# Optimization experiments

Hardware: AMD Instinct MI355X
Metric: run time of the kernel (lower is better)

The kernel has to match this reference:

```python
"""Two layers of a bidirectional hybrid encoder trunk with Griffin-style gated parallel token mixers.

Each layer (macaron layout, pre-RMSNorm, plain residual adds):
  x = x + 1/2 * SwiGLU_1(RMSNorm(x))
  h = RMSNorm(x)
  [u_ssm | q | k | v | B | C | xv] = h @ W_in            (one combined input projection)
  y_A = GLU(Re(C . (s_fwd + s_bwd)) + D*u_ssm)           (S5 complex-diagonal SSM, two directional scans)
  y_B = differential attention with rotary (non-causal, 128-query blocks)
  y_C = B * conv3(C * xv)                                (centred depthwise width-3 short conv)
  p_i = y_i @ W_branch[rows_i]                           (each branch to D_MODEL width)
  g   = sigmoid(h @ W_gate + b_gate)                     (one per-channel gate per branch)
  x = x + (g_A*p_A + g_B*p_B + g_C*p_C) @ W_out         (one output projection)
  x = x + 1/2 * SwiGLU_2(RMSNorm(x))
Final RMSNorm after the last layer.

Input x: (BATCH, SEQ, D_MODEL) float32. Output: (BATCH, SEQ, D_MODEL).
"""
import math
import jax, jax.numpy as jnp
from jax import lax
import numpy as np

D_MODEL = 2048
BATCH = 2
SEQ = 4096
DEPTH = 2

D_SSM = D_MODEL // 4
D_ATTN = D_MODEL // 2
D_CONV = D_MODEL // 4
SSM_GROUP = 16
SSM_GROUPS = D_SSM // SSM_GROUP
SSM_STATE = 64
DT_MIN = 0.001
DT_MAX = 0.1
ATTN_HEAD_DIM = 64
ATTN_HEADS = D_ATTN // (2 * ATTN_HEAD_DIM)
ATTN_V_DIM = 2 * ATTN_HEAD_DIM
Q_BLOCK = 128
ROPE_THETA = 10000.0
CONV_WIDTH = 3
D_FF = 5504
N_BRANCH = 3
NORM_EPS = 1e-6
D_IN = D_SSM + 3 * D_ATTN + 3 * D_CONV
SPLITS = tuple(int(s) for s in np.cumsum([D_SSM, D_ATTN, D_ATTN, D_ATTN, D_CONV, D_CONV]))


def rms_norm(x, g):
    xf = x.astype(jnp.float32)
    y = xf * lax.rsqrt(jnp.mean(xf * xf, axis=-1, keepdims=True) + NORM_EPS)
    return (y * g.astype(jnp.float32)).astype(x.dtype)


def swiglu(h, w13, w2):
    a, b = jnp.split(h @ w13, 2, axis=-1)
    return (jax.nn.silu(a) * b) @ w2


def rope_tables(seq_len, dtype):
    pos = jnp.arange(seq_len, dtype=jnp.float32)
    inv = ROPE_THETA ** (-jnp.arange(0, ATTN_HEAD_DIM, 2, dtype=jnp.float32) / ATTN_HEAD_DIM)
    ang = pos[:, None] * inv[None, :]
    return jnp.cos(ang).astype(dtype), jnp.sin(ang).astype(dtype)


def apply_rope(x, cos, sin):
    half = ATTN_HEAD_DIM // 2
    x1, x2 = x[..., :half], x[..., half:]
    c = cos[:, None, None, :]
    s = sin[:, None, None, :]
    return jnp.concatenate([x1 * c - x2 * s, x2 * c + x1 * s], axis=-1)


def _complex_linear_combine(left, right):
    a1r, a1i, b1r, b1i = left
    a2r, a2i, b2r, b2i = right
    ar = a1r * a2r - a1i * a2i
    ai = a1r * a2i + a1i * a2r
    br = a2r * b1r - a2i * b1i + b2r
    bi = a2r * b1i + a2i * b1r + b2i
    return ar, ai, br, bi


def s5_mixer(u, lam_re, lam_im, log_dt, b_re, b_im, c_re, c_im, d_skip, w_glu, b_glu):
    f32 = jnp.float32
    bsz, seq_len, _ = u.shape
    uf = u.astype(f32)
    ug = uf.reshape(bsz, seq_len, SSM_GROUPS, SSM_GROUP)
    bu_re = jnp.einsum('blgh,gnh->blgn', ug, b_re.astype(f32))
    bu_im = jnp.einsum('blgh,gnh->blgn', ug, b_im.astype(f32))
    state_re = jnp.zeros_like(bu_re)
    state_im = jnp.zeros_like(bu_im)
    for direction, rev in ((0, False), (1, True)):
        lr = lam_re[direction].astype(f32)
        li = lam_im[direction].astype(f32)
        dt = jnp.exp(log_dt[direction].astype(f32))[:, None]
        mag = jnp.exp(dt * lr)
        ar = mag * jnp.cos(dt * li)
        ai = mag * jnp.sin(dt * li)
        denom = lr * lr + li * li
        nr = ar - 1.0
        coef_re = (nr * lr + ai * li) / denom
        coef_im = (ai * lr - nr * li) / denom
        bb_re = coef_re * bu_re - coef_im * bu_im
        bb_im = coef_re * bu_im + coef_im * bu_re
        a_re = jnp.broadcast_to(ar, bb_re.shape)
        a_im = jnp.broadcast_to(ai, bb_im.shape)
        _, _, s_re, s_im = lax.associative_scan(
            _complex_linear_combine, (a_re, a_im, bb_re, bb_im), reverse=rev, axis=1)
        state_re = state_re + s_re
        state_im = state_im + s_im
    y = (jnp.einsum('blgn,ghn->blgh', state_re, c_re.astype(f32))
         - jnp.einsum('blgn,ghn->blgh', state_im, c_im.astype(f32)))
    y = y.reshape(bsz, seq_len, D_SSM) + d_skip.astype(f32) * uf
    y = jax.nn.gelu(y)
    y = y * jax.nn.sigmoid(y @ w_glu.astype(f32) + b_glu.astype(f32))
    return y.astype(u.dtype)


def diff_attention(q, k, v, cos, sin, lam_vec, subln_g, lambda_init):
    bsz, seq_len, _ = q.shape
    q = apply_rope(q.reshape(bsz, seq_len, ATTN_HEADS, 2, ATTN_HEAD_DIM), cos, sin)
    k = apply_rope(k.reshape(bsz, seq_len, ATTN_HEADS, 2, ATTN_HEAD_DIM), cos, sin)
    v = v.reshape(bsz, seq_len, ATTN_HEADS, ATTN_V_DIM)
    lv = lam_vec.astype(jnp.float32)
    lam = jnp.exp(jnp.sum(lv[0] * lv[1])) - jnp.exp(jnp.sum(lv[2] * lv[3])) + lambda_init
    scale = ATTN_HEAD_DIM ** -0.5
    n_blocks = seq_len // Q_BLOCK
    qb = q.reshape(bsz, n_blocks, Q_BLOCK, ATTN_HEADS, 2, ATTN_HEAD_DIM).transpose(1, 0, 2, 3, 4, 5)

    def attend_block(q_blk):
        s = jnp.einsum('bqhcd,bkhcd->bhcqk', q_blk, k).astype(jnp.float32) * scale
        p = jax.nn.softmax(s, axis=-1)
        w = p[:, :, 0] - lam * p[:, :, 1]
        return jnp.einsum('bhqk,bkhd->bqhd', w.astype(v.dtype), v)

    o = lax.map(attend_block, qb)
    o = o.transpose(1, 0, 2, 3, 4).reshape(bsz, seq_len, ATTN_HEADS, ATTN_V_DIM)
    o = rms_norm(o, subln_g) * (1.0 - lambda_init)
    return o.reshape(bsz, seq_len, D_ATTN)


def short_conv(bg, cg, xv, conv_w):
    z = cg * xv
    zc = lax.conv_general_dilated(
        z, conv_w[:, None, :].astype(z.dtype), window_strides=(1,),
        padding=((CONV_WIDTH // 2, CONV_WIDTH // 2),),
        dimension_numbers=('NWC', 'WIO', 'NWC'), feature_group_count=D_CONV)
    return bg * zc


def setup_inputs(seed: int = 0) -> dict:
    key = jax.random.key(seed)
    ks = jax.random.split(key, 26)
    f32 = jnp.float32
    nrm = lambda k, shape, s: jax.random.normal(k, shape, f32) * s
    x = jax.random.normal(ks[0], (BATCH, SEQ, D_MODEL), f32)
    norm_w = 1.0 + nrm(ks[1], (DEPTH, 3, D_MODEL), 0.01)
    ffn_w13 = nrm(ks[2], (DEPTH, 2, D_MODEL, 2 * D_FF), D_MODEL ** -0.5)
    ffn_w2 = nrm(ks[3], (DEPTH, 2, D_FF, D_MODEL), D_FF ** -0.5)
    w_in = nrm(ks[4], (DEPTH, D_MODEL, D_IN), D_MODEL ** -0.5)
    s5_lambda_re = -0.5 + nrm(ks[5], (DEPTH, 2, SSM_GROUPS, SSM_STATE), 0.01)
    s5_lambda_im = (math.pi * jnp.arange(SSM_STATE, dtype=f32)
                    + nrm(ks[6], (DEPTH, 2, SSM_GROUPS, SSM_STATE), 0.01))
    s5_log_dt = jax.random.uniform(ks[7], (DEPTH, 2, SSM_GROUPS), f32,
                                   minval=math.log(DT_MIN), maxval=math.log(DT_MAX))
    s5_b_re = nrm(ks[8], (DEPTH, SSM_GROUPS, SSM_STATE, SSM_GROUP), SSM_GROUP ** -0.5)
    s5_b_im = nrm(ks[9], (DEPTH, SSM_GROUPS, SSM_STATE, SSM_GROUP), SSM_GROUP ** -0.5)
    s5_c_re = nrm(ks[10], (DEPTH, SSM_GROUPS, SSM_GROUP, SSM_STATE), SSM_STATE ** -0.5)
    s5_c_im = nrm(ks[11], (DEPTH, SSM_GROUPS, SSM_GROUP, SSM_STATE), SSM_STATE ** -0.5)
    s5_d = nrm(ks[12], (DEPTH, D_SSM), 1.0)
    s5_w_glu = nrm(ks[13], (DEPTH, D_SSM, D_SSM), D_SSM ** -0.5)
    s5_b_glu = nrm(ks[14], (DEPTH, D_SSM), 0.01)
    diff_lambda = nrm(ks[15], (DEPTH, 4, ATTN_HEAD_DIM), 0.1)
    diff_subln = 1.0 + nrm(ks[16], (DEPTH, ATTN_V_DIM), 0.01)
    conv_w = nrm(ks[17], (DEPTH, CONV_WIDTH, D_CONV), CONV_WIDTH ** -0.5)
    w_branch = jnp.concatenate([
        nrm(ks[18], (DEPTH, D_SSM, D_MODEL), D_SSM ** -0.5),
        nrm(ks[19], (DEPTH, D_ATTN, D_MODEL), D_ATTN ** -0.5),
        nrm(ks[20], (DEPTH, D_CONV, D_MODEL), D_CONV ** -0.5)], axis=1)
    w_gate = nrm(ks[21], (DEPTH, D_MODEL, N_BRANCH * D_MODEL), D_MODEL ** -0.5)
    b_gate = nrm(ks[22], (DEPTH, N_BRANCH * D_MODEL), 0.01)
    w_out = nrm(ks[23], (DEPTH, D_MODEL, D_MODEL), D_MODEL ** -0.5)
    final_norm = 1.0 + nrm(ks[24], (D_MODEL,), 0.01)
    return {"x": x, "norm_w": norm_w, "ffn_w13": ffn_w13, "ffn_w2": ffn_w2, "w_in": w_in,
            "s5_lambda_re": s5_lambda_re, "s5_lambda_im": s5_lambda_im, "s5_log_dt": s5_log_dt,
            "s5_b_re": s5_b_re, "s5_b_im": s5_b_im, "s5_c_re": s5_c_re, "s5_c_im": s5_c_im,
            "s5_d": s5_d, "s5_w_glu": s5_w_glu, "s5_b_glu": s5_b_glu,
            "diff_lambda": diff_lambda, "diff_subln": diff_subln, "conv_w": conv_w,
            "w_branch": w_branch, "w_gate": w_gate, "b_gate": b_gate, "w_out": w_out,
            "final_norm": final_norm}


def reference(x, norm_w, ffn_w13, ffn_w2, w_in, s5_lambda_re, s5_lambda_im, s5_log_dt,
              s5_b_re, s5_b_im, s5_c_re, s5_c_im, s5_d, s5_w_glu, s5_b_glu,
              diff_lambda, diff_subln, conv_w, w_branch, w_gate, b_gate, w_out, final_norm):
    bsz, seq_len, _ = x.shape
    cos, sin = rope_tables(seq_len, x.dtype)
    r_a, r_b = D_SSM, D_SSM + D_ATTN
    for l in range(DEPTH):
        lambda_init = 0.8 - 0.6 * math.exp(-0.3 * l)
        x = x + 0.5 * swiglu(rms_norm(x, norm_w[l, 0]), ffn_w13[l, 0], ffn_w2[l, 0])
        h = rms_norm(x, norm_w[l, 1])
        u_ssm, q, k, v, bg, cg, xv = jnp.split(h @ w_in[l], SPLITS, axis=-1)
        y_a = s5_mixer(u_ssm, s5_lambda_re[l], s5_lambda_im[l], s5_log_dt[l],
                       s5_b_re[l], s5_b_im[l], s5_c_re[l], s5_c_im[l],
                       s5_d[l], s5_w_glu[l], s5_b_glu[l])
        y_b = diff_attention(q, k, v, cos, sin, diff_lambda[l], diff_subln[l], lambda_init)
        y_c = short_conv(bg, cg, xv, conv_w[l])
        p_a = y_a @ w_branch[l, :r_a]
        p_b = y_b @ w_branch[l, r_a:r_b]
        p_c = y_c @ w_branch[l, r_b:]
        g = jax.nn.sigmoid(h @ w_gate[l] + b_gate[l]).reshape(bsz, seq_len, N_BRANCH, D_MODEL)
        merged = g[:, :, 0] * p_a + g[:, :, 1] * p_b + g[:, :, 2] * p_c
        x = x + merged @ w_out[l]
        x = x + 0.5 * swiglu(rms_norm(x, norm_w[l, 2]), ffn_w13[l, 1], ffn_w2[l, 1])
    return rms_norm(x, final_norm)
```

## Files before the change

kernel.hip:

```cpp
#include <hip/hip_runtime.h>
#include <hip/hip_cooperative_groups.h>
#include <cstdio>
#include <cmath>
namespace cg = cooperative_groups;

#define LAS __attribute__((address_space(3)))
#define DI __device__ __forceinline__
typedef unsigned short bf16_t;
typedef short bf16x8 __attribute__((ext_vector_type(8)));
typedef short s16x4 __attribute__((ext_vector_type(4)));
typedef float f32x4 __attribute__((ext_vector_type(4)));
typedef float f32x16 __attribute__((ext_vector_type(16)));
typedef unsigned u32x4 __attribute__((ext_vector_type(4)));
typedef unsigned u32x2 __attribute__((ext_vector_type(2)));

constexpr int SEQ = 4096, M = 8192, DM = 2048, DFF = 5504, DSSM = 512, DATT = 1024, DCONV = 512, DIN = 5120, NGATE = 6144, NCOMB = DIN + NGATE, DEPTH = 2;
constexpr int LDS_BYTES = 147456, LDS_MISC = 147456 - 64;
constexpr float C2 = 0.125f * 1.4426950408889634f;

constexpr size_t al256(size_t x) { return (x + 255) & ~(size_t)255; }
constexpr size_t SZ_W13T = (size_t)2 * DFF * DM * 2, SZ_W2T = (size_t)DM * DFF * 2, SZ_WCOMB = (size_t)NCOMB * DM * 2, SZ_WGLU = (size_t)DSSM * DSSM * 2;
constexpr size_t SZ_WBR = (size_t)DM * DM * 2, SZ_WOUT = (size_t)DM * DM * 2;
constexpr size_t WS_W13T = 0;
constexpr size_t WS_W2T = WS_W13T + 4 * SZ_W13T;
constexpr size_t WS_WCOMB = WS_W2T + 4 * SZ_W2T;
constexpr size_t WS_WGLU = WS_WCOMB + 2 * SZ_WCOMB;
constexpr size_t WS_WBR = WS_WGLU + 2 * SZ_WGLU;
constexpr size_t WS_WOUT = WS_WBR + 2 * SZ_WBR;
constexpr size_t WS_ROPE = WS_WOUT + 2 * SZ_WOUT;
constexpr size_t WS_X = WS_ROPE + (size_t)2 * SEQ * 32 * 4;
constexpr size_t WS_H = WS_X + (size_t)M * DM * 4;
constexpr size_t WS_ACT = WS_H + (size_t)M * DM * 2;
constexpr size_t WS_U = WS_ACT + (size_t)M * DFF * 2;
constexpr size_t WS_Q = WS_U + (size_t)M * DSSM * 4;
constexpr size_t WS_K = WS_Q + (size_t)M * DATT * 2;
constexpr size_t WS_V = WS_K + (size_t)M * DATT * 2;
constexpr size_t WS_BG = WS_V + (size_t)M * DATT * 2;
constexpr size_t WS_CG = WS_BG + (size_t)M * DCONV * 2;
constexpr size_t WS_XV = WS_CG + (size_t)M * DCONV * 2;
constexpr size_t WS_GATE = WS_XV + (size_t)M * DCONV * 2;
constexpr size_t WS_YG = WS_GATE + (size_t)M * NGATE * 2;
constexpr size_t WS_YA = WS_YG + (size_t)M * DSSM * 2;
constexpr size_t WS_YB = WS_YA + (size_t)M * DSSM * 2;
constexpr size_t WS_YC = WS_YB + (size_t)M * DATT * 2;
constexpr size_t WS_MF = WS_YC + (size_t)M * DCONV * 2;
constexpr size_t WS_MB = WS_MF + (size_t)M * DM * 4;
constexpr size_t WS_SE = WS_MB + (size_t)M * DM * 2;
constexpr size_t WS_BAR = WS_SE + (size_t)4096 * 256 * 4;
constexpr size_t WS_END = WS_BAR + 16384;

typedef float f32x2_t __attribute__((ext_vector_type(2))); typedef __bf16 bf16x2_t __attribute__((ext_vector_type(2)));
DI unsigned pk2(float lo, float hi) { f32x2_t v = {lo, hi}; bf16x2_t b = __builtin_convertvector(v, bf16x2_t); return __builtin_bit_cast(unsigned, b); }
DI float bflo(unsigned w) { return __uint_as_float(w << 16); }
DI float bfhi(unsigned w) { return __uint_as_float(w & 0xffff0000u); }
DI float wave_sum(float v) {
#pragma unroll
    for (int o = 1; o < 64; o <<= 1) v += __shfl_xor(v, o);
    return v;
}
DI float sigmoidf_(float x) { return __builtin_amdgcn_rcpf(1.0f + __builtin_amdgcn_exp2f(-1.4426950408889634f * x)); }
DI float siluf_(float x) { return x * sigmoidf_(x); }
DI float gelu_tanh(float y) { const float z = 0.7978845608028654f * (y + 0.044715f * y * y * y); const float t = 1.0f - 2.0f / (1.0f + __expf(2.0f * z)); return 0.5f * y * (1.0f + t); }
#define LDS_WAIT() asm volatile("s_waitcnt lgkmcnt(0)" ::: "memory")

namespace pg8 {
constexpr int BM = 256, BK = 64, HALF = 128, HTB = HALF * BK * 2, STAGE_BYTES = 8 * HTB, NXCD = 8, WGM = 8;
DI int lds_byte(int r, int c) { const int st = (r >> 4) * 2 + (c >> 5), rr = r & 15, cc = c & 31, ob = rr * 64 + cc * 2; return st * 1024 + (ob ^ (((ob >> 9) & 1) << 5)); }
DI void stage_rc(int b, int& R, int& C) { const int st = b / 1024, sb = b % 1024, swz = sb ^ (((sb >> 9) & 1) << 5); R = (st >> 1) * 16 + swz / 64; C = (st & 1) * 32 + (swz % 64) / 2; }
DI int perm32(int rho) { const int n = rho >> 4, i = rho & 15; return 8 * (i >> 2) + 4 * n + (i & 3); }
struct Unit { int pm, pn; };
struct Gemm { const bf16_t* A; const bf16_t* Bt; int M, N, K; };
struct StaticOrder {
    int nM, nN, nwg, G, c;
    DI void init(int M_, int N_, int G_, int c_) { nM = M_ / BM; nN = N_ / BM; nwg = nM * nN; G = G_; c = c_; }
    DI bool next(int i, Unit& u) const {
        const long L = (long)i * G + c; if (L >= nwg) return false;
        int wgid = (int)L; { const int q = nwg / NXCD, r = nwg % NXCD, xcd = wgid % NXCD, off = wgid / NXCD; wgid = (xcd < r ? xcd * (q + 1) : r * (q + 1) + (xcd - r) * q) + off; }
        const int nig = WGM * nN, gid = wgid / nig, fm = gid * WGM, gsz = (nM - fm) < WGM ? (nM - fm) : WGM;
        u.pm = fm + ((wgid % nig) % gsz); u.pn = (wgid % nig) / gsz; return true;
    }
};
template <class Epi, bool ALIGN_EPI = true, bool SP2 = true>
DI void gemm_phase(LAS unsigned char* lds, const Gemm g, const StaticOrder& S, const Epi& E) {
    int tid_ = threadIdx.x; asm volatile("" : "+v"(tid_));
    const int tid = tid_, wid = __builtin_amdgcn_readfirstlane(tid >> 6), lane = tid & 63, wr = wid >> 2, wc = wid & 3, fr = lane & 15, fq = lane >> 4;
    const int K = g.K, nt = K / BK;
    unsigned voffA[2], voffB[2];
#pragma unroll
    for (int i = 0; i < 2; ++i) { int R, C; stage_rc(tid * 16 + i * 8192, R, C); const int Rb = Epi::PERM ? ((R & ~31) + perm32(R & 31)) : R;
        voffA[i] = (unsigned)(R * K + C) * 2u; voffB[i] = (unsigned)(Rb * K + C) * 2u; }
    const size_t kstep = (size_t)(BK * 2);
    const size_t hstep = (size_t)HALF * K * 2;
    const size_t tstep = 2 * hstep;
    const unsigned ldsw = (unsigned)wid * 1024u;
    const int aoff = lds_byte(wr * 64 + fr, fq * 8), boff = lds_byte(wc * 32 + fr, fq * 8);
#define PG8_SA(b, h) (((b) * 2 + (h)) * HTB)
#define PG8_SB(b, h) ((4 + (b) * 2 + (h)) * HTB)
#define PG8_STAGE(bufoff, gbase, voff) do { _Pragma("unroll") for (int _i = 0; _i < 2; ++_i) \
        __builtin_amdgcn_global_load_lds((const unsigned*)((const char*)(gbase) + (voff)[_i]), (LAS unsigned*)(lds + (bufoff) + ldsw + _i * 8192), 16, 0, 0); } while (0)
#define PG8_LDA(dst, b, h) do { _Pragma("unroll") for (int m = 0; m < 4; ++m) _Pragma("unroll") for (int k = 0; k < 2; ++k) dst[m][k] = *(const LAS bf16x8*)(lds + PG8_SA(b, h) + aoff + m * 2048 + k * 1024); } while (0)
#define PG8_LDB(dst, b, h) do { _Pragma("unroll") for (int n = 0; n < 2; ++n) _Pragma("unroll") for (int k = 0; k < 2; ++k) dst[n][k] = *(const LAS bf16x8*)(lds + PG8_SB(b, h) + boff + n * 2048 + k * 1024); } while (0)
#define PG8_MMA(ai, bj, At, Bt) do { __builtin_amdgcn_s_setprio(1); _Pragma("unroll") for (int m = 0; m < 4; ++m) _Pragma("unroll") for (int n = 0; n < 2; ++n) _Pragma("unroll") for (int k = 0; k < 2; ++k) \
        acc[ai][bj][m][n] = __builtin_amdgcn_mfma_f32_16x16x32_bf16(Bt[n][k], At[m][k], acc[ai][bj][m][n], 0, 0, 0); __builtin_amdgcn_s_setprio(0); } while (0)
#define PG8_WAIT_V(n) asm volatile("s_waitcnt vmcnt(" #n ")" ::: "memory")
#define PG8_WAIT_L(n) asm volatile("s_waitcnt lgkmcnt(" #n ")" ::: "memory")
#define PG8_BAR __builtin_amdgcn_s_barrier()
#define PG8_SCHED __builtin_amdgcn_sched_barrier(0)
    Unit cur, nxt; int ui = 0;
    if (!S.next(0, cur)) return;
    f32x4 acc[2][2][4][2];
#pragma unroll
    for (int a = 0; a < 2; ++a)
#pragma unroll
        for (int b = 0; b < 2; ++b)
#pragma unroll
            for (int m = 0; m < 4; ++m)
#pragma unroll
                for (int n = 0; n < 2; ++n) acc[a][b][m][n] = (f32x4){0.f, 0.f, 0.f, 0.f};
    bf16x8 At[4][2], B0[2][2], B1[2][2];
    const char* cA = (const char*)g.A + (size_t)cur.pm * tstep; const char* cB = (const char*)g.Bt + (size_t)cur.pn * tstep;
    if constexpr (SP2) {
        PG8_STAGE(PG8_SB(0, 0), cB, voffB); PG8_STAGE(PG8_SB(0, 1), cB + hstep, voffB); PG8_STAGE(PG8_SA(0, 0), cA, voffA); PG8_STAGE(PG8_SA(0, 1), cA + hstep, voffA);
        if (wr == 1) PG8_BAR;
        PG8_WAIT_V(2); PG8_BAR;
        PG8_STAGE(PG8_SB(1, 0), cB + kstep, voffB); PG8_STAGE(PG8_SA(1, 0), cA + kstep, voffA); PG8_STAGE(PG8_SB(1, 1), cB + hstep + kstep, voffB);
        PG8_WAIT_V(6); PG8_BAR;
    } else {
        PG8_STAGE(PG8_SB(0, 0), cB, voffB); PG8_STAGE(PG8_SA(0, 0), cA, voffA); PG8_STAGE(PG8_SB(0, 1), cB + hstep, voffB); PG8_STAGE(PG8_SA(0, 1), cA + hstep, voffA);
        if (wr == 1) PG8_BAR;
        PG8_WAIT_V(4); PG8_BAR;
        PG8_STAGE(PG8_SB(1, 0), cB + kstep, voffB); PG8_STAGE(PG8_SA(1, 0), cA + kstep, voffA); PG8_STAGE(PG8_SB(1, 1), cB + hstep + kstep, voffB);
        PG8_WAIT_V(6); PG8_BAR;
    }
    for (;;) {
        const bool has_next = S.next(ui + 1, nxt);
        const char* nA = has_next ? (const char*)g.A + (size_t)nxt.pm * tstep : cA; const char* nB = has_next ? (const char*)g.Bt + (size_t)nxt.pn * tstep : cB;
        for (int t = 0; t < nt; t += 2) {
            const bool last = (t == nt - 2);
            const char* a1 = cA + (size_t)(t + 1) * kstep;
            const char* a2 = last ? nA : cA + (size_t)(t + 2) * kstep; const char* b2 = last ? nB : cB + (size_t)(t + 2) * kstep;
            const char* a3 = a2 + kstep; const char* b3 = b2 + kstep;
            if constexpr (SP2) {
            PG8_LDB(B0, 0, 0); PG8_LDB(B1, 0, 1); PG8_SCHED; PG8_LDA(At, 0, 0); PG8_STAGE(PG8_SA(1, 1), a1 + hstep, voffA);
            PG8_WAIT_V(8); PG8_WAIT_L(0); PG8_BAR; PG8_MMA(0, 0, At, B0); PG8_MMA(0, 1, At, B1); PG8_BAR; PG8_SCHED;
            PG8_LDA(At, 0, 1); PG8_STAGE(PG8_SB(0, 0), b2, voffB); PG8_STAGE(PG8_SB(0, 1), b2 + hstep, voffB); PG8_STAGE(PG8_SA(0, 0), a2, voffA);
            PG8_WAIT_V(8); PG8_WAIT_L(0); PG8_BAR; PG8_MMA(1, 0, At, B0); PG8_MMA(1, 1, At, B1); PG8_BAR; PG8_SCHED;
            PG8_LDB(B0, 1, 0); PG8_LDB(B1, 1, 1); PG8_SCHED; PG8_LDA(At, 1, 0); PG8_STAGE(PG8_SA(0, 1), a2 + hstep, voffA);
            PG8_WAIT_V(8); PG8_WAIT_L(0); PG8_BAR; PG8_MMA(0, 0, At, B0); PG8_MMA(0, 1, At, B1); PG8_BAR; PG8_SCHED;
            PG8_LDA(At, 1, 1); PG8_STAGE(PG8_SB(1, 0), b3, voffB); PG8_STAGE(PG8_SB(1, 1), b3 + hstep, voffB); PG8_STAGE(PG8_SA(1, 0), a3, voffA);
            PG8_WAIT_V(8); PG8_WAIT_L(0); PG8_BAR; PG8_MMA(1, 0, At, B0); PG8_MMA(1, 1, At, B1); PG8_BAR; PG8_SCHED;
            } else {
            PG8_LDB(B0, 0, 0); PG8_SCHED; PG8_LDA(At, 0, 0); PG8_STAGE(PG8_SA(1, 1), a1 + hstep, voffA);
            PG8_WAIT_L(8); PG8_BAR; PG8_WAIT_L(0); PG8_MMA(0, 0, At, B0); PG8_BAR; PG8_SCHED;
            PG8_LDB(B1, 0, 1); PG8_STAGE(PG8_SB(0, 0), b2, voffB);
            PG8_BAR; PG8_WAIT_L(0); PG8_MMA(0, 1, At, B1); PG8_BAR;
            PG8_LDA(At, 0, 1); PG8_STAGE(PG8_SA(0, 0), a2, voffA);
            PG8_BAR; PG8_WAIT_L(0); PG8_MMA(1, 0, At, B0); PG8_BAR; PG8_SCHED;
            PG8_STAGE(PG8_SB(0, 1), b2 + hstep, voffB);
            PG8_WAIT_V(6); PG8_BAR; PG8_MMA(1, 1, At, B1); PG8_BAR;
            PG8_LDB(B0, 1, 0); PG8_SCHED; PG8_LDA(At, 1, 0); PG8_STAGE(PG8_SA(0, 1), a2 + hstep, voffA);
            PG8_WAIT_L(8); PG8_BAR; PG8_WAIT_L(0); PG8_MMA(0, 0, At, B0); PG8_BAR; PG8_SCHED;
            PG8_LDB(B1, 1, 1); PG8_STAGE(PG8_SB(1, 0), b3, voffB);
            PG8_BAR; PG8_WAIT_L(0); PG8_MMA(0, 1, At, B1); PG8_BAR;
            PG8_LDA(At, 1, 1); PG8_STAGE(PG8_SA(1, 0), a3, voffA);
            PG8_BAR; PG8_WAIT_L(0); PG8_MMA(1, 0, At, B0); PG8_BAR; PG8_SCHED;
            PG8_STAGE(PG8_SB(1, 1), b3 + hstep, voffB);
            PG8_WAIT_V(6); PG8_BAR; PG8_MMA(1, 1, At, B1); PG8_BAR;
            }
        }
        if constexpr (ALIGN_EPI) { if (wr == 0) PG8_BAR; }
        E(acc, cur, wr, wc, fr, fq);
        if (!has_next) break;
#pragma unroll
        for (int a = 0; a < 2; ++a)
#pragma unroll
            for (int b = 0; b < 2; ++b)
#pragma unroll
                for (int m = 0; m < 4; ++m)
#pragma unroll
                    for (int n = 0; n < 2; ++n) acc[a][b][m][n] = (f32x4){0.f, 0.f, 0.f, 0.f};
        cur = nxt; cA = nA; cB = nB; ++ui;
        if constexpr (ALIGN_EPI) { if (wr == 1) PG8_BAR; }
    }
    PG8_WAIT_V(0);
    if constexpr (!ALIGN_EPI) { if (wr == 0) PG8_BAR; }
    PG8_BAR;
#undef PG8_SA
#undef PG8_SB
#undef PG8_STAGE
#undef PG8_LDA
#undef PG8_LDB
#undef PG8_MMA
#undef PG8_WAIT_V
#undef PG8_WAIT_L
#undef PG8_BAR
#undef PG8_SCHED
}
typedef f32x4 Acc[2][2][4][2];

struct EpiSwiglu {
    static constexpr bool PERM = true; bf16_t* O;
    DI void operator()(const Acc& acc, const Unit& u, int wr, int wc, int fr, int fq) const {
        const int row0 = u.pm * BM + wr * 64 + fr, col0 = u.pn * 128 + wc * 32 + 8 * fq;
#pragma unroll
        for (int ai = 0; ai < 2; ++ai)
#pragma unroll
            for (int m = 0; m < 4; ++m) {
                bf16_t* rowp = O + (size_t)(row0 + ai * HALF + m * 16) * DFF + col0;
                const f32x4 a0 = acc[ai][0][m][0], a1 = acc[ai][0][m][1], b0 = acc[ai][1][m][0], b1 = acc[ai][1][m][1];
                float v[8];
#pragma unroll
                for (int e = 0; e < 4; ++e) { v[e] = siluf_(a0[e]) * b0[e]; v[4 + e] = siluf_(a1[e]) * b1[e]; }
                u32x4 w; w.x = pk2(v[0], v[1]); w.y = pk2(v[2], v[3]); w.z = pk2(v[4], v[5]); w.w = pk2(v[6], v[7]);
                *(u32x4*)rowp = w;
            }
    }
};
template <bool SRC_F32> struct EpiResid {
    static constexpr bool PERM = true; const void* src; bf16_t* dst; float scale;
    struct Grp { f32x4 f[4]; u32x4 h[2]; };
    DI void operator()(const Acc& acc, const Unit& u, int wr, int wc, int fr, int fq) const {
        const int row0 = u.pm * BM + wr * 64 + fr, col0 = u.pn * BM + wc * 32 + 8 * fq;
        Grp cur, nxt;
#define ER_LOAD(dstv, g) do { const size_t off_ = (size_t)(row0 + ((g) >> 2) * HALF + ((g) & 3) * 16) * DM + col0; \
        _Pragma("unroll") for (int bj_ = 0; bj_ < 2; ++bj_) { if (SRC_F32) { dstv.f[2 * bj_] = *(const f32x4*)((const float*)src + off_ + bj_ * HALF); dstv.f[2 * bj_ + 1] = *(const f32x4*)((const float*)src + off_ + bj_ * HALF + 4); } \
            else dstv.h[bj_] = *(const u32x4*)((const bf16_t*)src + off_ + bj_ * HALF); } } while (0)
        ER_LOAD(cur, 0);
#pragma unroll
        for (int g = 0; g < 8; ++g) {
            if (g < 7) ER_LOAD(nxt, g + 1);
            const size_t off = (size_t)(row0 + (g >> 2) * HALF + (g & 3) * 16) * DM + col0;
#pragma unroll
            for (int bj = 0; bj < 2; ++bj) { f32x4 s0, s1;
                if (SRC_F32) { s0 = cur.f[2 * bj]; s1 = cur.f[2 * bj + 1]; }
                else { const u32x4 hw = cur.h[bj]; s0 = (f32x4){bflo(hw.x), bfhi(hw.x), bflo(hw.y), bfhi(hw.y)}; s1 = (f32x4){bflo(hw.z), bfhi(hw.z), bflo(hw.w), bfhi(hw.w)}; }
                const f32x4 v0 = s0 + acc[g >> 2][bj][g & 3][0] * scale, v1 = s1 + acc[g >> 2][bj][g & 3][1] * scale;
                u32x4 w; w.x = pk2(v0[0], v0[1]); w.y = pk2(v0[2], v0[3]); w.z = pk2(v1[0], v1[1]); w.w = pk2(v1[2], v1[3]);
                *(u32x4*)(dst + off + bj * HALF) = w; }
            cur = nxt;
        }
#undef ER_LOAD
    }
};
struct EpiInGate {
    static constexpr bool PERM = true;
    unsigned char* ws; const float* bgate;
    DI void operator()(const Acc& acc, const Unit& u, int wr, int wc, int fr, int fq) const {
        const int pn = u.pn, row0 = u.pm * BM + wr * 64 + fr, cl0 = wc * 32 + 8 * fq;
        float* U = (float*)(ws + WS_U); bf16_t* GATE = (bf16_t*)(ws + WS_GATE); const float* COS = (const float*)(ws + WS_ROPE); const float* SIN = COS + SEQ * 32;
        if (pn < 2) {
#pragma unroll
            for (int ai = 0; ai < 2; ++ai)
#pragma unroll
                for (int m = 0; m < 4; ++m) { bf16_t* rowp = (bf16_t*)U + (size_t)(row0 + ai * HALF + m * 16) * DSSM + pn * 256 + cl0;
#pragma unroll
                    for (int bj = 0; bj < 2; ++bj) { const f32x4 v0 = acc[ai][bj][m][0], v1 = acc[ai][bj][m][1];
                        u32x4 w; w.x = pk2(v0[0], v0[1]); w.y = pk2(v0[2], v0[3]); w.z = pk2(v1[0], v1[1]); w.w = pk2(v1[2], v1[3]); *(u32x4*)(rowp + bj * HALF) = w; } }
        } else if (pn < 10) {
            const bool isq = pn < 6; const int tq = isq ? pn - 2 : pn - 6; bf16_t* dst = (bf16_t*)(ws + (isq ? WS_Q : WS_K)); const float sc = isq ? C2 : 1.0f;
            const int hc = 4 * tq + wc, d0 = 8 * fq;
#pragma unroll
            for (int ai = 0; ai < 2; ++ai)
#pragma unroll
                for (int m = 0; m < 4; ++m) { const int row = row0 + ai * HALF + m * 16, pos = row & (SEQ - 1);
                    const f32x4 c0 = *(const f32x4*)(COS + pos * 32 + d0), c1 = *(const f32x4*)(COS + pos * 32 + d0 + 4);
                    const f32x4 s0 = *(const f32x4*)(SIN + pos * 32 + d0), s1 = *(const f32x4*)(SIN + pos * 32 + d0 + 4);
                    const f32x4 x10 = acc[ai][0][m][0], x11 = acc[ai][0][m][1], x20 = acc[ai][1][m][0], x21 = acc[ai][1][m][1];
                    const f32x4 o10 = (x10 * c0 - x20 * s0) * sc, o11 = (x11 * c1 - x21 * s1) * sc, o20 = (x20 * c0 + x10 * s0) * sc, o21 = (x21 * c1 + x11 * s1) * sc;
                    bf16_t* rp = dst + (size_t)row * DATT + hc * 64 + d0;
                    u32x4 w; w.x = pk2(o10[0], o10[1]); w.y = pk2(o10[2], o10[3]); w.z = pk2(o11[0], o11[1]); w.w = pk2(o11[2], o11[3]); *(u32x4*)rp = w;
                    w.x = pk2(o20[0], o20[1]); w.y = pk2(o20[2], o20[3]); w.z = pk2(o21[0], o21[1]); w.w = pk2(o21[2], o21[3]); *(u32x4*)(rp + 32) = w; }
        } else if (pn < 20) {
            bf16_t* dst; int pitch, colt;
            if (pn < 14) { dst = (bf16_t*)(ws + WS_V); pitch = DATT; colt = (pn - 10) * 256; }
            else { const int which = (pn - 14) >> 1; dst = (bf16_t*)(ws + WS_BG + (size_t)which * (WS_CG - WS_BG)); pitch = DCONV; colt = ((pn - 14) & 1) * 256; }
#pragma unroll
            for (int ai = 0; ai < 2; ++ai)
#pragma unroll
                for (int m = 0; m < 4; ++m) { bf16_t* rp = dst + (size_t)(row0 + ai * HALF + m * 16) * pitch + colt + cl0;
#pragma unroll
                    for (int bj = 0; bj < 2; ++bj) { const f32x4 v0 = acc[ai][bj][m][0], v1 = acc[ai][bj][m][1];
                        u32x4 w; w.x = pk2(v0[0], v0[1]); w.y = pk2(v0[2], v0[3]); w.z = pk2(v1[0], v1[1]); w.w = pk2(v1[2], v1[3]); *(u32x4*)(rp + bj * HALF) = w; } }
        } else {
            const int gc0 = (pn - 20) * 256 + cl0;
            f32x4 bv[2][2];
#pragma unroll
            for (int bj = 0; bj < 2; ++bj)
#pragma unroll
                for (int n = 0; n < 2; ++n) bv[bj][n] = *(const f32x4*)(bgate + gc0 + bj * HALF + 4 * n);
#pragma unroll
            for (int ai = 0; ai < 2; ++ai)
#pragma unroll
                for (int m = 0; m < 4; ++m) { unsigned char* rp = (unsigned char*)GATE + (size_t)(row0 + ai * HALF + m * 16) * NGATE + gc0;
#pragma unroll
                    for (int bj = 0; bj < 2; ++bj) { const f32x4 v0 = acc[ai][bj][m][0] + bv[bj][0], v1 = acc[ai][bj][m][1] + bv[bj][1];
                        u32x2 w;
                        w.x = (unsigned)(sigmoidf_(v0[0]) * 255.0f + 0.5f) | ((unsigned)(sigmoidf_(v0[1]) * 255.0f + 0.5f) << 8) | ((unsigned)(sigmoidf_(v0[2]) * 255.0f + 0.5f) << 16) | ((unsigned)(sigmoidf_(v0[3]) * 255.0f + 0.5f) << 24);
                        w.y = (unsigned)(sigmoidf_(v1[0]) * 255.0f + 0.5f) | ((unsigned)(sigmoidf_(v1[1]) * 255.0f + 0.5f) << 8) | ((unsigned)(sigmoidf_(v1[2]) * 255.0f + 0.5f) << 16) | ((unsigned)(sigmoidf_(v1[3]) * 255.0f + 0.5f) << 24);
                        *(u32x2*)(rp + bj * HALF) = w; } }
        }
    }
};
struct EpiGLU {
    static constexpr bool PERM = true; const bf16_t* YG; bf16_t* YA; const float* bias;
    DI void operator()(const Acc& acc, const Unit& u, int wr, int wc, int fr, int fq) const {
        const int row0 = u.pm * BM + wr * 64 + fr, col0 = u.pn * BM + wc * 32 + 8 * fq;
        f32x4 bv[2][2];
#pragma unroll
        for (int bj = 0; bj < 2; ++bj) { bv[bj][0] = *(const f32x4*)(bias + col0 + bj * HALF); bv[bj][1] = *(const f32x4*)(bias + col0 + bj * HALF + 4); }
        u32x4 cur[2], nxt[2];
#define EG_LOAD(dstv, g) do { const size_t off_ = (size_t)(row0 + ((g) >> 2) * HALF + ((g) & 3) * 16) * DSSM + col0; dstv[0] = *(const u32x4*)(YG + off_); dstv[1] = *(const u32x4*)(YG + off_ + HALF); } while (0)
        EG_LOAD(cur, 0);
#pragma unroll
        for (int g = 0; g < 8; ++g) {
            if (g < 7) EG_LOAD(nxt, g + 1);
            const size_t off = (size_t)(row0 + (g >> 2) * HALF + (g & 3) * 16) * DSSM + col0;
#pragma unroll
            for (int bj = 0; bj < 2; ++bj) { const u32x4 y = cur[bj];
                const f32x4 v0 = acc[g >> 2][bj][g & 3][0] + bv[bj][0], v1 = acc[g >> 2][bj][g & 3][1] + bv[bj][1];
                u32x4 w; w.x = pk2(bflo(y.x) * sigmoidf_(v0[0]), bfhi(y.x) * sigmoidf_(v0[1])); w.y = pk2(bflo(y.y) * sigmoidf_(v0[2]), bfhi(y.y) * sigmoidf_(v0[3]));
                w.z = pk2(bflo(y.z) * sigmoidf_(v1[0]), bfhi(y.z) * sigmoidf_(v1[1])); w.w = pk2(bflo(y.w) * sigmoidf_(v1[2]), bfhi(y.w) * sigmoidf_(v1[3]));
                *(u32x4*)(YA + off + bj * HALF) = w; }
            cur[0] = nxt[0]; cur[1] = nxt[1];
        }
#undef EG_LOAD
    }
};
template <int IDX> struct EpiBranch {
    static constexpr bool PERM = true; const bf16_t* GATE; float* MF; bf16_t* MB;
    DI void operator()(const Acc& acc, const Unit& u, int wr, int wc, int fr, int fq) const {
        const int row0 = u.pm * BM + wr * 64 + fr, col0 = u.pn * BM + wc * 32 + 8 * fq;
        u32x2 gcur[2], gnxt[2]; u32x4 mcur[2], mnxt[2];
#define EB_LOAD(gd, md, g) do { const int row_ = row0 + ((g) >> 2) * HALF + ((g) & 3) * 16; \
        _Pragma("unroll") for (int bj_ = 0; bj_ < 2; ++bj_) { gd[bj_] = *(const u32x2*)((const unsigned char*)GATE + (size_t)row_ * NGATE + IDX * DM + col0 + bj_ * HALF); \
            if (IDX > 0) md[bj_] = *(const u32x4*)(MB + (size_t)row_ * DM + col0 + bj_ * HALF); } } while (0)
        EB_LOAD(gcur, mcur, 0);
#pragma unroll
        for (int g = 0; g < 8; ++g) {
            if (g < 7) EB_LOAD(gnxt, mnxt, g + 1);
            const int row = row0 + (g >> 2) * HALF + (g & 3) * 16;
#pragma unroll
            for (int bj = 0; bj < 2; ++bj) { const int col = col0 + bj * HALF; const u32x2 gw = gcur[bj]; constexpr float I255 = 1.0f / 255.0f;
                f32x4 v0 = acc[g >> 2][bj][g & 3][0] * I255, v1 = acc[g >> 2][bj][g & 3][1] * I255;
                v0[0] *= (float)(gw.x & 255u); v0[1] *= (float)((gw.x >> 8) & 255u); v0[2] *= (float)((gw.x >> 16) & 255u); v0[3] *= (float)(gw.x >> 24);
                v1[0] *= (float)(gw.y & 255u); v1[1] *= (float)((gw.y >> 8) & 255u); v1[2] *= (float)((gw.y >> 16) & 255u); v1[3] *= (float)(gw.y >> 24);
                if (IDX > 0) { const u32x4 pm_ = mcur[bj];
                    v0[0] += bflo(pm_.x); v0[1] += bfhi(pm_.x); v0[2] += bflo(pm_.y); v0[3] += bfhi(pm_.y);
                    v1[0] += bflo(pm_.z); v1[1] += bfhi(pm_.z); v1[2] += bflo(pm_.w); v1[3] += bfhi(pm_.w); }
                u32x4 w; w.x = pk2(v0[0], v0[1]); w.y = pk2(v0[2], v0[3]); w.z = pk2(v1[0], v1[1]); w.w = pk2(v1[2], v1[3]);
                *(u32x4*)(MB + (size_t)row * DM + col) = w; }
            gcur[0] = gnxt[0]; gcur[1] = gnxt[1];
            if (IDX > 0) { mcur[0] = mnxt[0]; mcur[1] = mnxt[1]; }
        }
#undef EB_LOAD
    }
};
}

DI void transpose_item(const float* W, int ldw, int K, bf16_t* WT, LAS float* scr, int k0, int nsrc0, int ndst0, int lane) {
#pragma unroll 8
    for (int i = 0; i < 32; ++i) { const int kk = 2 * i + (lane >> 5); scr[kk * 33 + (lane & 31)] = W[(size_t)(k0 + kk) * ldw + nsrc0 + (lane & 31)]; }
    LDS_WAIT();
    const int c = lane & 7;
#pragma unroll
    for (int j = 0; j < 4; ++j) { const int n = (lane >> 3) + 8 * j; const LAS float* s = scr + (8 * c) * 33 + n;
        u32x4 o; o.x = pk2(s[0 * 33], s[1 * 33]); o.y = pk2(s[2 * 33], s[3 * 33]); o.z = pk2(s[4 * 33], s[5 * 33]); o.w = pk2(s[6 * 33], s[7 * 33]);
        *(u32x4*)(WT + (size_t)(ndst0 + n) * K + k0 + 8 * c) = o; }
    LDS_WAIT();
}
DI void conv_matrix(const float* W, int ldw, int K, int Ndst, bf16_t* WT, int kind, int gw, int NGW, LAS float* scr, int lane) {
    const int nblk = Ndst / 32, nitems = (K / 64) * nblk;
    for (int it = gw; it < nitems; it += NGW) {
        const int kb = it / nblk, nb = it - kb * nblk, n = 32 * nb; int src = n;
        if (kind == 1) { const int pn = n >> 8, r = n & 255; src = (r < 128) ? 128 * pn + r : DFF + 128 * pn + (r - 128); }
        else if (kind == 2) { if (n >= 512 && n < 2560) { const int n1 = n - 512, t = n1 >> 8, r = n1 & 255, half = r >> 7, i = r & 127, hcl = i >> 5; src = 512 + 256 * t + 64 * hcl + 32 * half; } }
        transpose_item(W, ldw, K, WT, scr, 64 * kb, src, n, lane);
    }
}

template <bool OUT_F32>
DI void norm_rows(const float* X, const float* g, void* out, int gw, int NGW, int lane) {
    for (int m = gw; m < M; m += NGW) {
        const f32x4* xr = (const f32x4*)(X + (size_t)m * DM) + lane;
        f32x4 v[8]; float s = 0.f;
#pragma unroll
        for (int j = 0; j < 8; ++j) { v[j] = xr[64 * j]; s += (v[j][0] * v[j][0] + v[j][1] * v[j][1]) + (v[j][2] * v[j][2] + v[j][3] * v[j][3]); }
        f32x4 gvv[8];
#pragma unroll
        for (int j = 0; j < 8; ++j) gvv[j] = ((const f32x4*)g)[64 * j + lane];
        const float r = 1.0f / sqrtf(wave_sum(s) * (1.0f / DM) + 1e-6f);
#pragma unroll
        for (int j = 0; j < 8; ++j) { const f32x4 o = v[j] * r * gvv[j];
            if (OUT_F32) ((f32x4*)((float*)out + (size_t)m * DM))[64 * j + lane] = o;
            else { u32x2 w; w.x = pk2(o[0], o[1]); w.y = pk2(o[2], o[3]); ((u32x2*)((bf16_t*)out + (size_t)m * DM))[64 * j + lane] = w; } }
    }
}

template <bool OUT_F32>
DI void norm_rows_b(const bf16_t* X, const float* g, void* out, int gw, int NGW, int lane) {
    for (int m = gw; m < M; m += NGW) {
        const u32x4* xr = (const u32x4*)(X + (size_t)m * DM) + lane;
        u32x4 w[4]; float s = 0.f;
#pragma unroll
        for (int j = 0; j < 4; ++j) w[j] = xr[64 * j];
        f32x4 gv[4][2];
#pragma unroll
        for (int j = 0; j < 4; ++j) { gv[j][0] = ((const f32x4*)g)[2 * (64 * j + lane)]; gv[j][1] = ((const f32x4*)g)[2 * (64 * j + lane) + 1]; }
        f32x4 v[4][2];
#pragma unroll
        for (int j = 0; j < 4; ++j) { v[j][0] = (f32x4){bflo(w[j].x), bfhi(w[j].x), bflo(w[j].y), bfhi(w[j].y)}; v[j][1] = (f32x4){bflo(w[j].z), bfhi(w[j].z), bflo(w[j].w), bfhi(w[j].w)};
#pragma unroll
            for (int q = 0; q < 2; ++q) s += (v[j][q][0] * v[j][q][0] + v[j][q][1] * v[j][q][1]) + (v[j][q][2] * v[j][q][2] + v[j][q][3] * v[j][q][3]); }
        const float r = 1.0f / sqrtf(wave_sum(s) * (1.0f / DM) + 1e-6f);
#pragma unroll
        for (int j = 0; j < 4; ++j) { const f32x4 o0 = v[j][0] * r * gv[j][0], o1 = v[j][1] * r * gv[j][1];
            if (OUT_F32) { f32x4* op = (f32x4*)((float*)out + (size_t)m * DM) + 2 * (64 * j + lane); op[0] = o0; op[1] = o1; }
            else { u32x4 ow; ow.x = pk2(o0[0], o0[1]); ow.y = pk2(o0[2], o0[3]); ow.z = pk2(o1[0], o1[1]); ow.w = pk2(o1[2], o1[3]); ((u32x4*)((bf16_t*)out + (size_t)m * DM))[64 * j + lane] = ow; } }
    }
}

constexpr int KP = 272, VP = 288, ATT_STAGE = 64 * KP + 64 * VP, ATT_X = 2 * ATT_STAGE;
static_assert(ATT_X + 65536 <= LDS_BYTES, "attention LDS");
#define MFMA32(a, b, c) __builtin_amdgcn_mfma_f32_32x32x16_bf16((a), (b), (c), 0, 0, 0)
typedef short v4i16_t __attribute__((ext_vector_type(4)));
DI s16x4 vtr(const LAS unsigned char* p) { return __builtin_bit_cast(s16x4, __builtin_amdgcn_ds_read_tr16_b64_v4i16((LAS v4i16_t*)p)); }

template <bool QK, bool PV>
DI void att_step(int t, LAS unsigned char* lds, const bf16_t* kg, const bf16_t* vg, int srow, int sch, int r, int h, int c, int voff0,
                 const bf16x8 (&qf)[4], f32x16 (&O)[4], bf16x8 (&pf)[4], float& mrun, float& lrun) {
    const LAS unsigned char* kbase = lds + (t & 1) * (64 * KP);
    const LAS unsigned char* vbase = lds + 2 * 64 * KP + ((t - 1) & 1) * (64 * VP);
    u32x4 kr[2], vr[2];
    const bool ldk = QK && (t + 1 < 64);
    if (ldk) {
#pragma unroll
        for (int i = 0; i < 2; ++i) kr[i] = *(const u32x4*)(kg + (size_t)((t + 1) * 64 + i * 32) * DATT);
    }
    if (QK) {
#pragma unroll
        for (int i = 0; i < 2; ++i) vr[i] = *(const u32x4*)(vg + (size_t)(t * 64 + i * 32) * DATT);
    }
    f32x16 S[2]; bf16x8 pfn[4]; s16x4 vA[4][2], vB[4][2];
#define VFRAG_LOAD(dstv, dt_) do { _Pragma("unroll") for (int kk_ = 0; kk_ < 4; ++kk_) { \
        const LAS unsigned char* vp_ = vbase + voff0 + (16 * kk_) * VP + 64 * (dt_); dstv[kk_][0] = vtr(vp_); dstv[kk_][1] = vtr(vp_ + 8 * VP); } } while (0)
#define PV_MMA(srcv, dt_) do { _Pragma("unroll") for (int kk_ = 0; kk_ < 4; ++kk_) { \
        const bf16x8 vf_ = __builtin_shufflevector(srcv[kk_][0], srcv[kk_][1], 0, 1, 2, 3, 4, 5, 6, 7); O[dt_] = MFMA32(vf_, pf[kk_], O[dt_]); } } while (0)
    if (QK) {
        bf16x8 kf[2][4];
#pragma unroll
        for (int kti = 0; kti < 2; ++kti)
#pragma unroll
            for (int ks = 0; ks < 4; ++ks) kf[kti][ks] = *(const LAS bf16x8*)(kbase + (32 * kti + r) * KP + c * 128 + (16 * ks + 8 * h) * 2);
        if (PV) VFRAG_LOAD(vA, 0);
        __builtin_amdgcn_sched_barrier(0);
#pragma unroll
        for (int kti = 0; kti < 2; ++kti)
#pragma unroll
            for (int ks = 0; ks < 4; ++ks) { if (ks == 0) { f32x16 z; _Pragma("unroll") for (int i = 0; i < 16; ++i) z[i] = 0.f; S[kti] = MFMA32(kf[kti][ks], qf[ks], z); } else S[kti] = MFMA32(kf[kti][ks], qf[ks], S[kti]); }
        float tm0 = fmaxf(fmaxf(S[0][0], S[0][1]), S[0][2]), tm1 = fmaxf(fmaxf(S[1][0], S[1][1]), S[1][2]);
#pragma unroll
        for (int i = 3; i < 15; i += 2) { tm0 = fmaxf(fmaxf(tm0, S[0][i]), S[0][i + 1]); tm1 = fmaxf(fmaxf(tm1, S[1][i]), S[1][i + 1]); }
        float tmax = fmaxf(fmaxf(tm0, tm1), fmaxf(S[0][15], S[1][15]));
        if (!PV || __builtin_amdgcn_ballot_w64(tmax > mrun + 8.0f) != 0ull) {
            tmax = fmaxf(tmax, __shfl_xor(tmax, 32));
            const float mnew = !PV ? tmax : fmaxf(tmax, mrun);
            const float alpha = !PV ? 1.0f : __builtin_amdgcn_exp2f(mrun - mnew);
            mrun = mnew; lrun *= alpha;
            if (PV) {
#pragma unroll
                for (int dt = 0; dt < 4; ++dt)
#pragma unroll
                    for (int i = 0; i < 16; ++i) O[dt][i] *= alpha;
#pragma unroll
                for (int kk = 0; kk < 4; ++kk) { u32x4 w = __builtin_bit_cast(u32x4, pf[kk]);
                    w.x = pk2(bflo(w.x) * alpha, bfhi(w.x) * alpha); w.y = pk2(bflo(w.y) * alpha, bfhi(w.y) * alpha); w.z = pk2(bflo(w.z) * alpha, bfhi(w.z) * alpha); w.w = pk2(bflo(w.w) * alpha, bfhi(w.w) * alpha);
                    pf[kk] = __builtin_bit_cast(bf16x8, w); }
            }
        }
        __builtin_amdgcn_sched_barrier(0);
    } else {
        VFRAG_LOAD(vA, 0);
    }
    if (PV) VFRAG_LOAD(vB, 1);
    if (QK) {
        f32x2_t ls2 = {0.f, 0.f};
#pragma unroll
        for (int kti = 0; kti < 2; ++kti)
#pragma unroll
            for (int i = 0; i < 16; i += 2) { f32x2_t p2; p2.x = __builtin_amdgcn_exp2f(S[kti][i] - mrun); p2.y = __builtin_amdgcn_exp2f(S[kti][i + 1] - mrun); S[kti][i] = p2.x; S[kti][i + 1] = p2.y; ls2 += p2; }
        lrun += ls2.x + ls2.y;
#pragma unroll
        for (int kk = 0; kk < 4; ++kk) { const int kti = kk >> 1, s = kk & 1; u32x4 w; w.x = pk2(S[kti][8 * s + 0], S[kti][8 * s + 1]); w.y = pk2(S[kti][8 * s + 2], S[kti][8 * s + 3]);
            w.z = pk2(S[kti][8 * s + 4], S[kti][8 * s + 5]); w.w = pk2(S[kti][8 * s + 6], S[kti][8 * s + 7]); pfn[kk] = __builtin_bit_cast(bf16x8, w); }
    }
    if (PV) {
        PV_MMA(vA, 0); VFRAG_LOAD(vA, 2); PV_MMA(vB, 1); VFRAG_LOAD(vB, 3); PV_MMA(vA, 2); PV_MMA(vB, 3);
    }
#ifdef ATT_INTERLEAVE
    if (QK && PV) {
        __builtin_amdgcn_sched_group_barrier(0x100, 8, 0);
#pragma unroll
        for (int gi = 0; gi < 16; ++gi) { __builtin_amdgcn_sched_group_barrier(0x008, 1, 0); __builtin_amdgcn_sched_group_barrier(0x402, 6, 0); if (gi == 1 || gi == 5) __builtin_amdgcn_sched_group_barrier(0x100, 8, 0); }
    }
#endif
    __builtin_amdgcn_sched_barrier(0);
    if (QK) {
#pragma unroll
        for (int kk = 0; kk < 4; ++kk) pf[kk] = pfn[kk];
        LAS unsigned char* nk = lds + ((t + 1) & 1) * (64 * KP); LAS unsigned char* nv = lds + 2 * 64 * KP + (t & 1) * (64 * VP);
        if (ldk) {
#pragma unroll
            for (int i = 0; i < 2; ++i) *(LAS u32x4*)(nk + (srow + 32 * i) * KP + sch * 16) = kr[i];
        }
#pragma unroll
        for (int i = 0; i < 2; ++i) *(LAS u32x4*)(nv + (srow + 32 * i) * VP + sch * 16) = vr[i];
    }
    __syncthreads();
#undef VFRAG_LOAD
#undef PV_MMA
}

DI void attn_phase(LAS unsigned char* lds, const bf16_t* Q, const bf16_t* K, const bf16_t* V, bf16_t* YB, const float* lamvec, const float* subln, float lambda_init, int vcu, int G) {
    int tid_ = threadIdx.x; asm volatile("" : "+v"(tid_));
    const int tid = tid_, lane = tid & 63, wave = __builtin_amdgcn_readfirstlane(tid >> 6), r = lane & 31, h = lane >> 5, qs = wave & 3, c = wave >> 2;
    const float lam = __expf(wave_sum(lamvec[lane] * lamvec[64 + lane])) - __expf(wave_sum(lamvec[128 + lane] * lamvec[192 + lane])) + lambda_init;
    const int srow = tid >> 4, sch = tid & 15;
    const int tq = (lane & 15) >> 2, tp = lane & 3, blk = (lane >> 4) & 1;
    for (int item = vcu; item < 512; item += G) {
        const int pair = item >> 5, qb = item & 31, b = pair >> 3, hd = pair & 7;
        const int rowq = b * SEQ + qb * 128 + qs * 32 + r;
        bf16x8 qf[4];
#pragma unroll
        for (int ks = 0; ks < 4; ++ks) qf[ks] = *(const bf16x8*)(Q + (size_t)rowq * DATT + hd * 128 + c * 64 + 16 * ks + 8 * h);
        f32x16 O[4];
#pragma unroll
        for (int dt = 0; dt < 4; ++dt)
#pragma unroll
            for (int i = 0; i < 16; ++i) O[dt][i] = 0.f;
        float mrun = 0.f, lrun = 0.f;
        const bf16_t* kg = K + (size_t)(b * SEQ + srow) * DATT + hd * 128 + sch * 8;
        const bf16_t* vg = V + (size_t)(b * SEQ + srow) * DATT + hd * 128 + sch * 8;
        u32x4 kr[2], vr[2];
#pragma unroll
        for (int i = 0; i < 2; ++i) kr[i] = *(const u32x4*)(kg + (size_t)(i * 32) * DATT);
#pragma unroll
        for (int i = 0; i < 2; ++i) *(LAS u32x4*)(lds + (srow + 32 * i) * KP + sch * 16) = kr[i];
        __syncthreads();
        bf16x8 pf[4];
#pragma unroll
        for (int i = 0; i < 4; ++i) pf[i] = (bf16x8){0, 0, 0, 0, 0, 0, 0, 0};
        const int voff0 = (4 * h + tq) * VP + (16 * blk) * 2 + 8 * tp;
        att_step<true, false>(0, lds, kg, vg, srow, sch, r, h, c, voff0, qf, O, pf, mrun, lrun);
        for (int t = 1; t < 64; ++t) att_step<true, true>(t, lds, kg, vg, srow, sch, r, h, c, voff0, qf, O, pf, mrun, lrun);
        att_step<false, true>(64, lds, kg, vg, srow, sch, r, h, c, voff0, qf, O, pf, mrun, lrun);
        const float ltot = lrun + __shfl_xor(lrun, 32), inv = 1.0f / ltot;
        LAS float* X = (LAS float*)(lds + ATT_X + qs * 16384);
        if (c == 1) { const float sc = lam * inv;
#pragma unroll
            for (int dt = 0; dt < 4; ++dt)
#pragma unroll
                for (int i = 0; i < 16; ++i) X[(dt * 16 + i) * 64 + lane] = O[dt][i] * sc; }
        __syncthreads();
        if (c == 0) {
            float ss = 0.f;
#pragma unroll
            for (int dt = 0; dt < 4; ++dt)
#pragma unroll
                for (int i = 0; i < 16; ++i) { const float o = O[dt][i] * inv - X[(dt * 16 + i) * 64 + lane]; O[dt][i] = o; ss += o * o; }
            ss += __shfl_xor(ss, 32);
            const float rn = (1.0f / sqrtf(ss * (1.0f / 128.0f) + 1e-6f)) * (1.0f - lambda_init);
            bf16_t* op = YB + (size_t)rowq * DATT + hd * 128;
#pragma unroll
            for (int dt = 0; dt < 4; ++dt)
#pragma unroll
                for (int g4 = 0; g4 < 4; ++g4) { const int d = 32 * dt + 8 * g4 + 4 * h; const f32x4 gv = *(const f32x4*)(subln + d);
                    u32x2 w; w.x = pk2(O[dt][4 * g4 + 0] * rn * gv[0], O[dt][4 * g4 + 1] * rn * gv[1]); w.y = pk2(O[dt][4 * g4 + 2] * rn * gv[2], O[dt][4 * g4 + 3] * rn * gv[3]);
                    *(u32x2*)(op + d) = w; }
        }
        __syncthreads();
    }
}

constexpr int S5_WAVE_LDS = 12800, S5_SP = 132;
struct S5Par { float ar, ai, cr, ci; };
DI S5Par s5_par(const float* lre, const float* lim, const float* ldt, int dir, int g, int n) {
    const float dt = expf(ldt[dir * 32 + g]), lr = lre[(dir * 32 + g) * 64 + n], li = lim[(dir * 32 + g) * 64 + n];
    const float mag = expf(dt * lr); S5Par p; p.ar = mag * cosf(dt * li); p.ai = mag * sinf(dt * li);
    const float den = lr * lr + li * li, nr = p.ar - 1.0f; p.cr = (nr * lr + p.ai * li) / den; p.ci = (p.ai * lr - nr * li) / den; return p;
}
DI void s5_load_u(LAS float* us, const float* U, int b, int g, int c, int lane) {
    const u32x4* up = (const u32x4*)((const bf16_t*)U + (size_t)(b * SEQ + c * 64 + lane) * DSSM + g * 16);
#pragma unroll
    for (int j = 0; j < 2; ++j) { const u32x4 w = up[j];
        *(LAS f32x4*)(us + lane * 16 + 8 * j) = (f32x4){bflo(w.x), bfhi(w.x), bflo(w.y), bfhi(w.y)}; *(LAS f32x4*)(us + lane * 16 + 8 * j + 4) = (f32x4){bflo(w.z), bfhi(w.z), bflo(w.w), bfhi(w.w)}; }
    LDS_WAIT(); __builtin_amdgcn_wave_barrier();
}
DI void s5_bu(const LAS float* us, int t, const float (&Bre)[16], const float (&Bim)[16], float& bur, float& bui) {
    float r0 = 0.f, r1 = 0.f, i0 = 0.f, i1 = 0.f;
#pragma unroll
    for (int j = 0; j < 4; ++j) { const f32x4 u = *(const LAS f32x4*)(us + t * 16 + 4 * j);
        r0 += u[0] * Bre[4 * j + 0]; r1 += u[1] * Bre[4 * j + 1]; r0 += u[2] * Bre[4 * j + 2]; r1 += u[3] * Bre[4 * j + 3];
        i0 += u[0] * Bim[4 * j + 0]; i1 += u[1] * Bim[4 * j + 1]; i0 += u[2] * Bim[4 * j + 2]; i1 += u[3] * Bim[4 * j + 3]; }
    bur = r0 + r1; bui = i0 + i1;
}
struct URow { f32x4 v[4]; };
DI URow s5_ldu(const LAS float* us, int t) { URow u;
#pragma unroll
    for (int j = 0; j < 4; ++j) u.v[j] = *(const LAS f32x4*)(us + t * 16 + 4 * j);
    return u; }
DI void s5_bu_r(const URow& u, const float (&Bre)[16], const float (&Bim)[16], float& bur, float& bui) {
    float r0 = 0.f, r1 = 0.f, i0 = 0.f, i1 = 0.f;
#pragma unroll
    for (int j = 0; j < 4; ++j) {
        r0 += u.v[j][0] * Bre[4 * j + 0]; r1 += u.v[j][1] * Bre[4 * j + 1]; r0 += u.v[j][2] * Bre[4 * j + 2]; r1 += u.v[j][3] * Bre[4 * j + 3];
        i0 += u.v[j][0] * Bim[4 * j + 0]; i1 += u.v[j][1] * Bim[4 * j + 1]; i0 += u.v[j][2] * Bim[4 * j + 2]; i1 += u.v[j][3] * Bim[4 * j + 3]; }
    bur = r0 + r1; bui = i0 + i1;
}
DI void s5_pass1(LAS unsigned char* lds, const float* U, float* SE, const float* lre, const float* lim, const float* ldt, const float* bre, const float* bim, int gw, int NGW) {
    int tid_ = threadIdx.x; asm volatile("" : "+v"(tid_));
    const int lane = tid_ & 63, wave = __builtin_amdgcn_readfirstlane(tid_ >> 6);
    LAS float* us = (LAS float*)(lds + wave * S5_WAVE_LDS);
    for (int item = gw; item < 4096; item += NGW) {
        const int c = item & 63, bg = item >> 6, g = bg & 31, b = bg >> 5;
        const S5Par pf = s5_par(lre, lim, ldt, 0, g, lane), pb = s5_par(lre, lim, ldt, 1, g, lane);
        float Bre[16], Bim[16];
#pragma unroll
        for (int j = 0; j < 4; ++j) { const f32x4 a = *(const f32x4*)(bre + (size_t)(g * 64 + lane) * 16 + 4 * j), bb = *(const f32x4*)(bim + (size_t)(g * 64 + lane) * 16 + 4 * j);
#pragma unroll
            for (int e = 0; e < 4; ++e) { Bre[4 * j + e] = a[e]; Bim[4 * j + e] = bb[e]; } }
        s5_load_u(us, U, b, g, c, lane);
        float efr = 0.f, efi = 0.f, ebr = 0.f, ebi = 0.f, pwr = 1.f, pwi = 0.f;
#pragma unroll 4
        for (int t = 0; t < 64; ++t) {
            float bur, bui; s5_bu(us, t, Bre, Bim, bur, bui);
            const float fr_ = pf.cr * bur - pf.ci * bui, fi_ = pf.cr * bui + pf.ci * bur;
            const float nfr = pf.ar * efr - pf.ai * efi + fr_, nfi = pf.ar * efi + pf.ai * efr + fi_; efr = nfr; efi = nfi;
            const float br_ = pb.cr * bur - pb.ci * bui, bi_ = pb.cr * bui + pb.ci * bur;
            ebr += pwr * br_ - pwi * bi_; ebi += pwr * bi_ + pwi * br_;
            const float npr = pwr * pb.ar - pwi * pb.ai, npi = pwr * pb.ai + pwi * pb.ar; pwr = npr; pwi = npi;
        }
        float* se = SE + (size_t)item * 256 + lane; se[0] = efr; se[64] = efi; se[128] = ebr; se[192] = ebi;
        __builtin_amdgcn_wave_barrier();
    }
}
DI void s5_pass2(LAS unsigned char* lds, const float* U, const float* SE, bf16_t* YG, const float* lre, const float* lim, const float* ldt, const float* bre, const float* bim,
                 const float* cre, const float* cim, const float* dsk, int gw, int NGW) {
    int tid_ = threadIdx.x; asm volatile("" : "+v"(tid_));
    const int lane = tid_ & 63, wave = __builtin_amdgcn_readfirstlane(tid_ >> 6), l15 = lane & 15, l4 = lane >> 4;
    LAS float* us = (LAS float*)(lds + wave * S5_WAVE_LDS); LAS float* Ss = us + 1024;
    for (int item = gw; item < 4096; item += NGW) {
        const int c = item & 63, bg = item >> 6, g = bg & 31, b = bg >> 5;
        const S5Par pf = s5_par(lre, lim, ldt, 0, g, lane), pb = s5_par(lre, lim, ldt, 1, g, lane);
        float Bre[16], Bim[16], Cm[32];
#pragma unroll
        for (int j = 0; j < 4; ++j) { const f32x4 a = *(const f32x4*)(bre + (size_t)(g * 64 + lane) * 16 + 4 * j), bb = *(const f32x4*)(bim + (size_t)(g * 64 + lane) * 16 + 4 * j);
#pragma unroll
            for (int e = 0; e < 4; ++e) { Bre[4 * j + e] = a[e]; Bim[4 * j + e] = bb[e]; } }
#pragma unroll
        for (int m = 0; m < 16; ++m) { Cm[m] = cre[(size_t)(g * 16 + l15) * 64 + 4 * m + l4]; Cm[16 + m] = -cim[(size_t)(g * 16 + l15) * 64 + 4 * m + l4]; }
        s5_load_u(us, U, b, g, c, lane);
        float afr = pf.ar, afi = pf.ai, abr = pb.ar, abi = pb.ai;
#pragma unroll
        for (int i = 0; i < 6; ++i) { const float x = afr * afr - afi * afi, y = 2.f * afr * afi; afr = x; afi = y; const float z = abr * abr - abi * abi, w = 2.f * abr * abi; abr = z; abi = w; }
        float sfr = 0.f, sfi = 0.f, sbr = 0.f, sbi = 0.f;
        const float* seb = SE + (size_t)(bg * 64) * 256 + lane;
#pragma unroll 1
        for (int c8 = 0; c8 < 64; c8 += 8) {
            float er[8], ei[8], br[8], bi[8];
#pragma unroll
            for (int j = 0; j < 8; ++j) { er[j] = seb[(size_t)(c8 + j) * 256]; ei[j] = seb[(size_t)(c8 + j) * 256 + 64]; br[j] = seb[(size_t)(63 - c8 - j) * 256 + 128]; bi[j] = seb[(size_t)(63 - c8 - j) * 256 + 192]; }
#pragma unroll
            for (int j = 0; j < 8; ++j) {
                if (c8 + j < c) { const float x = afr * sfr - afi * sfi + er[j], y = afr * sfi + afi * sfr + ei[j]; sfr = x; sfi = y; }
                if (63 - c8 - j > c) { const float x = abr * sbr - abi * sbi + br[j], y = abr * sbi + abi * sbr + bi[j]; sbr = x; sbi = y; }
            }
        }
        f32x4 Y[4];
#pragma unroll
        for (int s = 0; s < 4; ++s) Y[s] = (f32x4){0.f, 0.f, 0.f, 0.f};
#pragma unroll
        for (int sub = 0; sub < 4; ++sub) {
            URow ucur = s5_ldu(us, 16 * sub);
#pragma unroll 4
            for (int tt = 0; tt < 16; ++tt) {
                const URow unxt = s5_ldu(us, (16 * sub + tt + 1) & 63);
                float bur, bui; s5_bu_r(ucur, Bre, Bim, bur, bui); ucur = unxt;
                const float fr_ = pf.cr * bur - pf.ci * bui, fi_ = pf.cr * bui + pf.ci * bur;
                const float x = pf.ar * sfr - pf.ai * sfi + fr_, y = pf.ar * sfi + pf.ai * sfr + fi_; sfr = x; sfi = y;
                Ss[tt * S5_SP + lane] = sfr; Ss[tt * S5_SP + 64 + lane] = sfi;
            }
            LDS_WAIT(); __builtin_amdgcn_wave_barrier();
#pragma unroll
            for (int m = 0; m < 32; ++m) { const float bv = Ss[l15 * S5_SP + 4 * m + l4]; Y[sub] = __builtin_amdgcn_mfma_f32_16x16x4f32(Cm[m], bv, Y[sub], 0, 0, 0); }
            LDS_WAIT(); __builtin_amdgcn_wave_barrier();
        }
#pragma unroll
        for (int sub = 3; sub >= 0; --sub) {
            URow ucur = s5_ldu(us, 16 * sub + 15);
#pragma unroll 4
            for (int tt = 15; tt >= 0; --tt) {
                const URow unxt = s5_ldu(us, (16 * sub + tt - 1) & 63);
                float bur, bui; s5_bu_r(ucur, Bre, Bim, bur, bui); ucur = unxt;
                const float br_ = pb.cr * bur - pb.ci * bui, bi_ = pb.cr * bui + pb.ci * bur;
                const float x = pb.ar * sbr - pb.ai * sbi + br_, y = pb.ar * sbi + pb.ai * sbr + bi_; sbr = x; sbi = y;
                Ss[tt * S5_SP + lane] = sbr; Ss[tt * S5_SP + 64 + lane] = sbi;
            }
            LDS_WAIT(); __builtin_amdgcn_wave_barrier();
#pragma unroll
            for (int m = 0; m < 32; ++m) { const float bv = Ss[l15 * S5_SP + 4 * m + l4]; Y[sub] = __builtin_amdgcn_mfma_f32_16x16x4f32(Cm[m], bv, Y[sub], 0, 0, 0); }
            LDS_WAIT(); __builtin_amdgcn_wave_barrier();
        }
        const f32x4 dv = *(const f32x4*)(dsk + g * 16 + 4 * l4);
#pragma unroll
        for (int sub = 0; sub < 4; ++sub) { const int t = 16 * sub + l15; const f32x4 uv = *(const LAS f32x4*)(us + t * 16 + 4 * l4);
            float y[4];
#pragma unroll
            for (int v = 0; v < 4; ++v) y[v] = gelu_tanh(Y[sub][v] + dv[v] * uv[v]);
            u32x2 w; w.x = pk2(y[0], y[1]); w.y = pk2(y[2], y[3]);
            *(u32x2*)(YG + (size_t)(b * SEQ + c * 64 + t) * DSSM + g * 16 + 4 * l4) = w; }
        LDS_WAIT(); __builtin_amdgcn_wave_barrier();
    }
}

DI void conv_phase(const bf16_t* BG, const bf16_t* CG, const bf16_t* XV, const float* cw, bf16_t* YC, int gt, int NT) {
    for (int idx = gt; idx < M * 64; idx += NT) {
        const int row = idx >> 6, ch = (idx & 63) * 8, t = row & (SEQ - 1);
        const size_t o = (size_t)row * DCONV + ch;
        const u32x4 zero = {0u, 0u, 0u, 0u};
        const u32x4 c1 = *(const u32x4*)(CG + o), x1 = *(const u32x4*)(XV + o), bgv = *(const u32x4*)(BG + o);
        const u32x4 c0 = t > 0 ? *(const u32x4*)(CG + o - DCONV) : zero, x0 = t > 0 ? *(const u32x4*)(XV + o - DCONV) : zero;
        const u32x4 c2 = t < SEQ - 1 ? *(const u32x4*)(CG + o + DCONV) : zero, x2 = t < SEQ - 1 ? *(const u32x4*)(XV + o + DCONV) : zero;
        float y[8];
#pragma unroll
        for (int j = 0; j < 4; ++j) {
            const float w0a = cw[ch + 2 * j], w0b = cw[ch + 2 * j + 1], w1a = cw[DCONV + ch + 2 * j], w1b = cw[DCONV + ch + 2 * j + 1], w2a = cw[2 * DCONV + ch + 2 * j], w2b = cw[2 * DCONV + ch + 2 * j + 1];
            y[2 * j] = bflo(bgv[j]) * (w0a * bflo(c0[j]) * bflo(x0[j]) + w1a * bflo(c1[j]) * bflo(x1[j]) + w2a * bflo(c2[j]) * bflo(x2[j]));
            y[2 * j + 1] = bfhi(bgv[j]) * (w0b * bfhi(c0[j]) * bfhi(x0[j]) + w1b * bfhi(c1[j]) * bfhi(x1[j]) + w2b * bfhi(c2[j]) * bfhi(x2[j]));
        }
        u32x4 w; w.x = pk2(y[0], y[1]); w.y = pk2(y[2], y[3]); w.z = pk2(y[4], y[5]); w.w = pk2(y[6], y[7]);
        *(u32x4*)(YC + o) = w;
    }
}

#define XB_TMO      128
#define XB_XCNT(j)  (256  + 64 * (j))
#define XB_XSUB(j)  (1280 + 64 * (j))
#define XB_XGEN(j)  (2304 + 64 * (j))
#define XB_TOP      3328
#define XB_TOPGEN   3392
#define XCD_BAR_WORDS 3456
#define XB_SPIN_CAP (1u << 18)
DI unsigned xb_ld(unsigned* p)              { return __hip_atomic_load(p, __ATOMIC_RELAXED, __HIP_MEMORY_SCOPE_AGENT); }
DI unsigned xb_add(unsigned* p, unsigned v) { return __hip_atomic_fetch_add(p, v, __ATOMIC_RELAXED, __HIP_MEMORY_SCOPE_AGENT); }
DI unsigned xb_xcc_id() { return (unsigned)__builtin_amdgcn_s_getreg((3 << 11) | 20) & 0xFu; }
#define XB_SPIN(cond, bar) do { unsigned _sp = 0; while (cond) { __builtin_amdgcn_s_sleep(1); \
    if ((++_sp & 255u) == 0u) { if (xb_ld(&(bar)[XB_TMO])) break; if (_sp > XB_SPIN_CAP) { atomicAdd(&(bar)[XB_TMO], 1u); break; } } } } while (0)
struct XcdBarrier { unsigned* bar; unsigned x; volatile LAS unsigned* st; };
DI XcdBarrier xcd_barrier_post(unsigned* bar, volatile LAS unsigned* st) {
    XcdBarrier b; b.bar = bar; b.x = xb_xcc_id(); b.st = st;
    if (threadIdx.x == 0) (void)xb_add(&bar[XB_XCNT(b.x)], 1u);
    return b;
}
DI void xcd_barrier_complete(unsigned* bar, unsigned x, unsigned& nloc, unsigned& nx) {
    const unsigned G = gridDim.x * gridDim.y * gridDim.z;
    unsigned sum, cnt, mine, sp = 0u;
    for (;;) {
        sum = 0u; cnt = 0u; mine = 0u;
#pragma unroll
        for (unsigned j = 0; j < 16; ++j) { const unsigned c = xb_ld(&bar[XB_XCNT(j)]); sum += c; cnt += (c > 0u) ? 1u : 0u; mine = (j == x) ? c : mine; }
        if (sum == G) break;
        __builtin_amdgcn_s_sleep(1);
        if ((++sp & 255u) == 0u) { if (xb_ld(&bar[XB_TMO])) break; if (sp > XB_SPIN_CAP) { atomicAdd(&bar[XB_TMO], 1u); break; } }
    }
    nloc = mine > 0u ? mine : 1u; nx = cnt > 0u ? cnt : 1u;
}
DI void xcd_barrier(const XcdBarrier& b) {
    asm volatile("s_waitcnt vmcnt(0)" ::: "memory");
    __syncthreads();
    if (threadIdx.x == 0) {
        unsigned* bar = b.bar;
        __builtin_amdgcn_s_waitcnt(0);
        unsigned nloc = b.st[0], nx = b.st[1];
        if (nloc == 0u) { xcd_barrier_complete(bar, b.x, nloc, nx); b.st[0] = nloc; b.st[1] = nx; }
        const unsigned old = xb_add(&bar[XB_XSUB(b.x)], 1u);
        const unsigned gen = old / nloc;
        if (old + 1u == (gen + 1u) * nloc) {
            __builtin_amdgcn_fence(__ATOMIC_RELEASE, "agent");
            asm volatile("s_waitcnt vmcnt(0)" ::: "memory");
            const unsigned og = xb_add(&bar[XB_TOP], 1u);
            const unsigned tg = og / nx;
            if (og + 1u == (tg + 1u) * nx) xb_add(&bar[XB_TOPGEN], 1u);
            else XB_SPIN(xb_ld(&bar[XB_TOPGEN]) == tg, bar);
            __builtin_amdgcn_fence(__ATOMIC_ACQUIRE, "agent");
            xb_add(&bar[XB_XGEN(b.x)], 1u);
            asm volatile("s_waitcnt vmcnt(0)" ::: "memory");
        } else {
            XB_SPIN(xb_ld(&bar[XB_XGEN(b.x)]) == gen, bar);
            __builtin_amdgcn_fence(__ATOMIC_ACQUIRE, "agent");
            asm volatile("s_waitcnt vmcnt(0)" ::: "memory");
        }
    }
    __syncthreads();
}

#ifndef REP_PREP
#define REP_PREP 1
#endif
#ifndef REP_NORM
#define REP_NORM 1
#endif
#ifndef REP_ATT
#define REP_ATT 1
#endif
#ifndef REP_S5
#define REP_S5 1
#endif
#ifndef REP_SYNC
#define REP_SYNC 1
#endif
#define GSYNC() do { for (int rs_ = 0; rs_ < REP_SYNC; ++rs_) xcd_barrier(xbar); } while (0)
struct Params { const float* in[23]; float* out; unsigned char* ws; };
template <int OFF> DI unsigned long long karg_u64() { unsigned long long v; auto ka = __builtin_amdgcn_kernarg_segment_ptr();
    asm volatile("s_load_dwordx2 %0, %1, %2\n\ts_waitcnt lgkmcnt(0)" : "=s"(v) : "s"(ka), "n"(OFF) : "memory"); return v; }
#define ARG_IN(i) ((const float*)(const __attribute__((address_space(1))) float*)karg_u64<8 * (i)>())
#define ARG_OUT() ((float*)(__attribute__((address_space(1))) float*)karg_u64<8 * 23>())
#define ARG_WS() ((unsigned char*)(__attribute__((address_space(1))) unsigned char*)karg_u64<8 * 24>())

__global__ void __launch_bounds__(512, 2) fwd_megakernel(Params p) {
    extern __shared__ __attribute__((aligned(16))) unsigned char lds_raw[];
    LAS unsigned char* lds = (LAS unsigned char*)lds_raw;
    cg::grid_group grid = cg::this_grid();
    const int G = gridDim.x, bid = blockIdx.x;
    if (threadIdx.x < 16) ((LAS unsigned*)(lds + LDS_MISC))[threadIdx.x] = 0u;
    if (bid == 0) { unsigned* bw = (unsigned*)(ARG_WS() + WS_BAR); for (int i = threadIdx.x; i < XCD_BAR_WORDS; i += 512) bw[i] = 0u; }
    __syncthreads();
#define IDS() int tidk = threadIdx.x; asm volatile("" : "+v"(tidk)); const int lane = tidk & 63, wave = __builtin_amdgcn_readfirstlane(tidk >> 6); \
    const int gw = bid * 8 + wave, NGW = G * 8, gt = bid * 512 + tidk, NT = G * 512; (void)lane; (void)gw; (void)NGW; (void)gt; (void)NT

    for (int rep_ = 0; rep_ < REP_PREP; ++rep_) {
        IDS(); unsigned char* ws = ARG_WS();
        LAS float* scr = (LAS float*)(lds + wave * 16384);
        { const float* w13 = ARG_IN(2); for (int i = 0; i < 4; ++i) conv_matrix(w13 + (size_t)i * DM * 2 * DFF, 2 * DFF, DM, 2 * DFF, (bf16_t*)(ws + WS_W13T + i * SZ_W13T), 1, gw, NGW, scr, lane); }
        { const float* w2 = ARG_IN(3); for (int i = 0; i < 4; ++i) conv_matrix(w2 + (size_t)i * DFF * DM, DM, DFF, DM, (bf16_t*)(ws + WS_W2T + i * SZ_W2T), 0, gw, NGW, scr, lane); }
        for (int l = 0; l < 2; ++l) {
            bf16_t* wc = (bf16_t*)(ws + WS_WCOMB + l * SZ_WCOMB);
            conv_matrix(ARG_IN(4) + (size_t)l * DM * DIN, DIN, DM, DIN, wc, 2, gw, NGW, scr, lane);
            conv_matrix(ARG_IN(19) + (size_t)l * DM * NGATE, NGATE, DM, NGATE, wc + (size_t)DIN * DM, 0, gw, NGW, scr, lane);
            conv_matrix(ARG_IN(13) + (size_t)l * DSSM * DSSM, DSSM, DSSM, DSSM, (bf16_t*)(ws + WS_WGLU + l * SZ_WGLU), 0, gw, NGW, scr, lane);
            bf16_t* wb = (bf16_t*)(ws + WS_WBR + l * SZ_WBR); const float* wbs = ARG_IN(18) + (size_t)l * DM * DM;
            conv_matrix(wbs, DM, DSSM, DM, wb, 0, gw, NGW, scr, lane);
            conv_matrix(wbs + (size_t)DSSM * DM, DM, DATT, DM, wb + (size_t)DM * DSSM, 0, gw, NGW, scr, lane);
            conv_matrix(wbs + (size_t)(DSSM + DATT) * DM, DM, DCONV, DM, wb + (size_t)DM * (DSSM + DATT), 0, gw, NGW, scr, lane);
            conv_matrix(ARG_IN(21) + (size_t)l * DM * DM, DM, DM, DM, (bf16_t*)(ws + WS_WOUT + l * SZ_WOUT), 0, gw, NGW, scr, lane);
        }
        float* COS = (float*)(ws + WS_ROPE); float* SIN = COS + SEQ * 32;
        for (int idx = gt; idx < SEQ * 32; idx += NT) { const int pos = idx >> 5, d = idx & 31; const float inv = powf(10000.0f, -(float)(2 * d) / 64.0f); const float ang = (float)pos * inv; COS[idx] = cosf(ang); SIN[idx] = sinf(ang); }
    }
    grid.sync();
    XcdBarrier xbar = xcd_barrier_post((unsigned*)(ARG_WS() + WS_BAR), (volatile LAS unsigned*)(lds + LDS_MISC));

    for (int l = 0; l < DEPTH; ++l) {
        { IDS(); unsigned char* ws = ARG_WS();
          if (l == 0) norm_rows<false>(ARG_IN(0), ARG_IN(1) + (size_t)(l * 3 + 0) * DM, ws + WS_H, gw, NGW, lane);
          else norm_rows_b<false>((const bf16_t*)(ws + WS_X), ARG_IN(1) + (size_t)(l * 3 + 0) * DM, ws + WS_H, gw, NGW, lane); }
        GSYNC();
        { unsigned char* ws = ARG_WS(); pg8::Gemm g{(const bf16_t*)(ws + WS_H), (const bf16_t*)(ws + WS_W13T + (size_t)(l * 2 + 0) * SZ_W13T), M, 2 * DFF, DM}; pg8::StaticOrder S; S.init(M, 2 * DFF, G, bid);
          pg8::EpiSwiglu E{(bf16_t*)(ws + WS_ACT)}; pg8::gemm_phase(lds, g, S, E); }
        GSYNC();
        { unsigned char* ws = ARG_WS();
          pg8::Gemm g{(const bf16_t*)(ws + WS_ACT), (const bf16_t*)(ws + WS_W2T + (size_t)(l * 2 + 0) * SZ_W2T), M, DM, DFF}; pg8::StaticOrder S; S.init(M, DM, G, bid);
          if (l == 0) { pg8::EpiResid<true> E{(const void*)ARG_IN(0), (bf16_t*)(ws + WS_X), 0.5f}; pg8::gemm_phase(lds, g, S, E); }
          else { pg8::EpiResid<false> E{(const void*)(ws + WS_X), (bf16_t*)(ws + WS_X), 0.5f}; pg8::gemm_phase(lds, g, S, E); } }
        GSYNC();
        for (int rep_ = 0; rep_ < REP_NORM; ++rep_) { IDS(); unsigned char* ws = ARG_WS(); norm_rows_b<false>((const bf16_t*)(ws + WS_X), ARG_IN(1) + (size_t)(l * 3 + 1) * DM, ws + WS_H, gw, NGW, lane); }
        GSYNC();
        { unsigned char* ws = ARG_WS(); pg8::Gemm g{(const bf16_t*)(ws + WS_H), (const bf16_t*)(ws + WS_WCOMB + (size_t)l * SZ_WCOMB), M, NCOMB, DM}; pg8::StaticOrder S; S.init(M, NCOMB, G, bid);
          pg8::EpiInGate E{ws, ARG_IN(20) + (size_t)l * NGATE};
          pg8::gemm_phase(lds, g, S, E); }
        GSYNC();
        for (int rep_ = 0; rep_ < REP_S5; ++rep_) { IDS(); unsigned char* ws = ARG_WS();
          s5_pass1(lds, (const float*)(ws + WS_U), (float*)(ws + WS_SE), ARG_IN(5) + (size_t)l * 4096, ARG_IN(6) + (size_t)l * 4096, ARG_IN(7) + (size_t)l * 64,
                   ARG_IN(8) + (size_t)l * 32768, ARG_IN(9) + (size_t)l * 32768, gw, NGW);
          conv_phase((const bf16_t*)(ws + WS_BG), (const bf16_t*)(ws + WS_CG), (const bf16_t*)(ws + WS_XV), ARG_IN(17) + (size_t)l * 3 * DCONV, (bf16_t*)(ws + WS_YC), gt, NT); }
        GSYNC();
        for (int rep_ = 0; rep_ < REP_ATT; ++rep_) { unsigned char* ws = ARG_WS(); const float lambda_init = 0.8f - 0.6f * expf(-0.3f * (float)l);
          const int vcu = (G % 8 == 0) ? (bid % 8) * (G / 8) + bid / 8 : bid;
          attn_phase(lds, (const bf16_t*)(ws + WS_Q), (const bf16_t*)(ws + WS_K), (const bf16_t*)(ws + WS_V), (bf16_t*)(ws + WS_YB), ARG_IN(15) + (size_t)l * 256, ARG_IN(16) + (size_t)l * 128, lambda_init, vcu, G); }
        for (int rep_ = 0; rep_ < REP_S5; ++rep_) { IDS(); unsigned char* ws = ARG_WS();
          s5_pass2(lds, (const float*)(ws + WS_U), (const float*)(ws + WS_SE), (bf16_t*)(ws + WS_YG), ARG_IN(5) + (size_t)l * 4096, ARG_IN(6) + (size_t)l * 4096, ARG_IN(7) + (size_t)l * 64,
                   ARG_IN(8) + (size_t)l * 32768, ARG_IN(9) + (size_t)l * 32768, ARG_IN(10) + (size_t)l * 32768, ARG_IN(11) + (size_t)l * 32768, ARG_IN(12) + (size_t)l * DSSM, gw, NGW); }
        GSYNC();
        { unsigned char* ws = ARG_WS(); pg8::Gemm g{(const bf16_t*)(ws + WS_YG), (const bf16_t*)(ws + WS_WGLU + (size_t)l * SZ_WGLU), M, DSSM, DSSM}; pg8::StaticOrder S; S.init(M, DSSM, G, bid);
          pg8::EpiGLU E{(const bf16_t*)(ws + WS_YG), (bf16_t*)(ws + WS_YA), ARG_IN(14) + (size_t)l * DSSM}; pg8::gemm_phase(lds, g, S, E); }
        GSYNC();
        { unsigned char* ws = ARG_WS(); const bf16_t* wb = (const bf16_t*)(ws + WS_WBR + (size_t)l * SZ_WBR); pg8::StaticOrder S; S.init(M, DM, G, bid);
          pg8::Gemm g{(const bf16_t*)(ws + WS_YA), wb, M, DM, DSSM}; pg8::EpiBranch<0> E{(const bf16_t*)(ws + WS_GATE), (float*)(ws + WS_MF), (bf16_t*)(ws + WS_MB)}; pg8::gemm_phase(lds, g, S, E); }
        { unsigned char* ws = ARG_WS(); const bf16_t* wb = (const bf16_t*)(ws + WS_WBR + (size_t)l * SZ_WBR); pg8::StaticOrder S; S.init(M, DM, G, bid);
          pg8::Gemm g{(const bf16_t*)(ws + WS_YB), wb + (size_t)DM * DSSM, M, DM, DATT}; pg8::EpiBranch<1> E{(const bf16_t*)(ws + WS_GATE), (float*)(ws + WS_MF), (bf16_t*)(ws + WS_MB)}; pg8::gemm_phase(lds, g, S, E); }
        { unsigned char* ws = ARG_WS(); const bf16_t* wb = (const bf16_t*)(ws + WS_WBR + (size_t)l * SZ_WBR); pg8::StaticOrder S; S.init(M, DM, G, bid);
          pg8::Gemm g{(const bf16_t*)(ws + WS_YC), wb + (size_t)DM * (DSSM + DATT), M, DM, DCONV}; pg8::EpiBranch<2> E{(const bf16_t*)(ws + WS_GATE), (float*)(ws + WS_MF), (bf16_t*)(ws + WS_MB)}; pg8::gemm_phase(lds, g, S, E); }
        GSYNC();
        { unsigned char* ws = ARG_WS(); pg8::Gemm g{(const bf16_t*)(ws + WS_MB), (const bf16_t*)(ws + WS_WOUT + (size_t)l * SZ_WOUT), M, DM, DM}; pg8::StaticOrder S; S.init(M, DM, G, bid);
          pg8::EpiResid<false> E{(const void*)(ws + WS_X), (bf16_t*)(ws + WS_X), 1.0f}; pg8::gemm_phase(lds, g, S, E); }
        GSYNC();
        for (int rep_ = 0; rep_ < REP_NORM; ++rep_) { IDS(); unsigned char* ws = ARG_WS(); norm_rows_b<false>((const bf16_t*)(ws + WS_X), ARG_IN(1) + (size_t)(l * 3 + 2) * DM, ws + WS_H, gw, NGW, lane); }
        GSYNC();
        { unsigned char* ws = ARG_WS(); pg8::Gemm g{(const bf16_t*)(ws + WS_H), (const bf16_t*)(ws + WS_W13T + (size_t)(l * 2 + 1) * SZ_W13T), M, 2 * DFF, DM}; pg8::StaticOrder S; S.init(M, 2 * DFF, G, bid);
          pg8::EpiSwiglu E{(bf16_t*)(ws + WS_ACT)}; pg8::gemm_phase(lds, g, S, E); }
        GSYNC();
        { unsigned char* ws = ARG_WS(); pg8::Gemm g{(const bf16_t*)(ws + WS_ACT), (const bf16_t*)(ws + WS_W2T + (size_t)(l * 2 + 1) * SZ_W2T), M, DM, DFF}; pg8::StaticOrder S; S.init(M, DM, G, bid);
          pg8::EpiResid<false> E{(const void*)(ws + WS_X), (bf16_t*)(ws + WS_X), 0.5f}; pg8::gemm_phase(lds, g, S, E); }
        GSYNC();
    }
    for (int rep_ = 0; rep_ < REP_NORM; ++rep_) { IDS(); unsigned char* ws = ARG_WS(); norm_rows_b<true>((const bf16_t*)(ws + WS_X), ARG_IN(22), ARG_OUT(), gw, NGW, lane); }
}

extern "C" void kernel_launch(void* const* d_in, const int* in_sizes, int n_in, void* d_out, int out_size, void* d_ws, size_t ws_size, hipStream_t stream) {
    static int grid_blocks = 0;
    if (!grid_blocks) {
        if (n_in != 23 || out_size != M * DM || ws_size < WS_END) { fprintf(stderr, "kernel_launch: unexpected problem (n_in %d out %d ws %zu need %zu)\n", n_in, out_size, ws_size, (size_t)WS_END); grid_blocks = -1; return; }
        int dev = 0, cus = 0, per_cu = 0;
        (void)hipGetDevice(&dev);
        (void)hipDeviceGetAttribute(&cus, hipDeviceAttributeMultiprocessorCount, dev);
        (void)hipFuncSetAttribute((const void*)fwd_megakernel, hipFuncAttributeMaxDynamicSharedMemorySize, LDS_BYTES);
        (void)hipOccupancyMaxActiveBlocksPerMultiprocessor(&per_cu, (const void*)fwd_megakernel, 512, LDS_BYTES);
        if (per_cu < 1) per_cu = 1;
        grid_blocks = cus * per_cu;
    }
    if (grid_blocks < 0) return;
    Params p{};
    for (int i = 0; i < 23; ++i) p.in[i] = (const float*)d_in[i];
    p.out = (float*)d_out; p.ws = (unsigned char*)d_ws;
    void* args[] = {&p};
    hipError_t e = hipLaunchCooperativeKernel((void*)fwd_megakernel, dim3(grid_blocks), dim3(512), args, LDS_BYTES, stream);
    if (e != hipSuccess) fprintf(stderr, "cooperative launch failed: %s (grid %d)\n", hipGetErrorString(e), grid_blocks);
}
```

Baseline: 3.963 ms.

## Fuse three gated branch GEMMs into one K-segmented GEMM with accumulator rescaling

The SSM, attention and conv branch outputs now go into one contiguous DM-wide buffer, and the three branch weight slices become one matrix. The three separate branch GEMMs are replaced by one GEMM whose scheduler walks the K segments of each output tile in turn. Between segments the accumulator is rescaled by ratios of the 8-bit gates, so the gated sum is built in registers and written once. This removes the float merge-buffer read-modify-write and two extra passes over the output tiles. The cost is extra numerical error: gate ratios are clamped to avoid division by zero, so zero-valued gates are replaced by small nonzero values.

```diff
diff --git a/kernel.hip b/kernel.hip
--- a/kernel.hip
+++ b/kernel.hip
@@ -68,7 +68,7 @@
 DI int lds_byte(int r, int c) { const int st = (r >> 4) * 2 + (c >> 5), rr = r & 15, cc = c & 31, ob = rr * 64 + cc * 2; return st * 1024 + (ob ^ (((ob >> 9) & 1) << 5)); }
 DI void stage_rc(int b, int& R, int& C) { const int st = b / 1024, sb = b % 1024, swz = sb ^ (((sb >> 9) & 1) << 5); R = (st >> 1) * 16 + swz / 64; C = (st & 1) * 32 + (swz % 64) / 2; }
 DI int perm32(int rho) { const int n = rho >> 4, i = rho & 15; return 8 * (i >> 2) + 4 * n + (i & 3); }
-struct Unit { int pm, pn; };
+struct Unit { int pm, pn, koff, nt, seg; };
 struct Gemm { const bf16_t* A; const bf16_t* Bt; int M, N, K; };
 struct StaticOrder {
     int nM, nN, nwg, G, c;
@@ -77,11 +77,14 @@
         const long L = (long)i * G + c; if (L >= nwg) return false;
         int wgid = (int)L; { const int q = nwg / NXCD, r = nwg % NXCD, xcd = wgid % NXCD, off = wgid / NXCD; wgid = (xcd < r ? xcd * (q + 1) : r * (q + 1) + (xcd - r) * q) + off; }
         const int nig = WGM * nN, gid = wgid / nig, fm = gid * WGM, gsz = (nM - fm) < WGM ? (nM - fm) : WGM;
-        u.pm = fm + ((wgid % nig) % gsz); u.pn = (wgid % nig) / gsz; return true;
+        u.pm = fm + ((wgid % nig) % gsz); u.pn = (wgid % nig) / gsz; u.koff = 0; u.nt = 0; u.seg = 0; return true;
     }
 };
-template <class Epi, bool ALIGN_EPI = true, bool SP2 = true>
-DI void gemm_phase(LAS unsigned char* lds, const Gemm g, const StaticOrder& S, const Epi& E) {
+struct BranchOrder { StaticOrder base;
+    DI bool next(int i, Unit& u) const { if (!base.next(i / 3, u)) return false; const int sg = i % 3; u.seg = sg; u.koff = sg == 0 ? 0 : (sg == 1 ? DSSM : DSSM + DATT); u.nt = sg == 1 ? DATT / BK : DSSM / BK; return true; }
+};
+template <class Epi, class Sched = StaticOrder, bool ALIGN_EPI = true, bool SP2 = true>
+DI void gemm_phase(LAS unsigned char* lds, const Gemm g, const Sched& S, const Epi& E) {
     int tid_ = threadIdx.x; asm volatile("" : "+v"(tid_));
     const int tid = tid_, wid = __builtin_amdgcn_readfirstlane(tid >> 6), lane = tid & 63, wr = wid >> 2, wc = wid & 3, fr = lane & 15, fq = lane >> 4;
     const int K = g.K, nt = K / BK;
@@ -118,7 +121,8 @@
 #pragma unroll
                 for (int n = 0; n < 2; ++n) acc[a][b][m][n] = (f32x4){0.f, 0.f, 0.f, 0.f};
     bf16x8 At[4][2], B0[2][2], B1[2][2];
-    const char* cA = (const char*)g.A + (size_t)cur.pm * tstep; const char* cB = (const char*)g.Bt + (size_t)cur.pn * tstep;
+    const char* cA = (const char*)g.A + (size_t)cur.pm * tstep + (size_t)cur.koff * 2; const char* cB = (const char*)g.Bt + (size_t)cur.pn * tstep + (size_t)cur.koff * 2;
+    int ntc = cur.nt ? cur.nt : nt;
     if constexpr (SP2) {
         PG8_STAGE(PG8_SB(0, 0), cB, voffB); PG8_STAGE(PG8_SB(0, 1), cB + hstep, voffB); PG8_STAGE(PG8_SA(0, 0), cA, voffA); PG8_STAGE(PG8_SA(0, 1), cA + hstep, voffA);
         if (wr == 1) PG8_BAR;
@@ -134,9 +138,9 @@
     }
     for (;;) {
         const bool has_next = S.next(ui + 1, nxt);
-        const char* nA = has_next ? (const char*)g.A + (size_t)nxt.pm * tstep : cA; const char* nB = has_next ? (const char*)g.Bt + (size_t)nxt.pn * tstep : cB;
-        for (int t = 0; t < nt; t += 2) {
-            const bool last = (t == nt - 2);
+        const char* nA = has_next ? (const char*)g.A + (size_t)nxt.pm * tstep + (size_t)nxt.koff * 2 : cA; const char* nB = has_next ? (const char*)g.Bt + (size_t)nxt.pn * tstep + (size_t)nxt.koff * 2 : cB;
+        for (int t = 0; t < ntc; t += 2) {
+            const bool last = (t == ntc - 2);
             const char* a1 = cA + (size_t)(t + 1) * kstep;
             const char* a2 = last ? nA : cA + (size_t)(t + 2) * kstep; const char* b2 = last ? nB : cB + (size_t)(t + 2) * kstep;
             const char* a3 = a2 + kstep; const char* b3 = b2 + kstep;
@@ -171,6 +175,7 @@
         if constexpr (ALIGN_EPI) { if (wr == 0) PG8_BAR; }
         E(acc, cur, wr, wc, fr, fq);
         if (!has_next) break;
+        if (!(Epi::HOOK && nxt.seg != 0)) {
 #pragma unroll
         for (int a = 0; a < 2; ++a)
 #pragma unroll
@@ -179,7 +184,8 @@
                 for (int m = 0; m < 4; ++m)
 #pragma unroll
                     for (int n = 0; n < 2; ++n) acc[a][b][m][n] = (f32x4){0.f, 0.f, 0.f, 0.f};
-        cur = nxt; cA = nA; cB = nB; ++ui;
+        }
+        cur = nxt; cA = nA; cB = nB; ++ui; ntc = cur.nt ? cur.nt : nt;
         if constexpr (ALIGN_EPI) { if (wr == 1) PG8_BAR; }
     }
     PG8_WAIT_V(0);
@@ -199,7 +205,7 @@
 typedef f32x4 Acc[2][2][4][2];
 
 struct EpiSwiglu {
-    static constexpr bool PERM = true; bf16_t* O;
+    static constexpr bool PERM = true, HOOK = false; bf16_t* O;
     DI void operator()(const Acc& acc, const Unit& u, int wr, int wc, int fr, int fq) const {
         const int row0 = u.pm * BM + wr * 64 + fr, col0 = u.pn * 128 + wc * 32 + 8 * fq;
 #pragma unroll
@@ -217,7 +223,7 @@
     }
 };
 template <bool SRC_F32> struct EpiResid {
-    static constexpr bool PERM = true; const void* src; bf16_t* dst; float scale;
+    static constexpr bool PERM = true, HOOK = false; const void* src; bf16_t* dst; float scale;
     struct Grp { f32x4 f[4]; u32x4 h[2]; };
     DI void operator()(const Acc& acc, const Unit& u, int wr, int wc, int fr, int fq) const {
         const int row0 = u.pm * BM + wr * 64 + fr, col0 = u.pn * BM + wc * 32 + 8 * fq;
@@ -243,7 +249,7 @@
     }
 };
 struct EpiInGate {
-    static constexpr bool PERM = true;
+    static constexpr bool PERM = true, HOOK = false;
     unsigned char* ws; const float* bgate;
     DI void operator()(const Acc& acc, const Unit& u, int wr, int wc, int fr, int fq) const {
         const int pn = u.pn, row0 = u.pm * BM + wr * 64 + fr, cl0 = wc * 32 + 8 * fq;
@@ -302,7 +308,7 @@
     }
 };
 struct EpiGLU {
-    static constexpr bool PERM = true; const bf16_t* YG; bf16_t* YA; const float* bias;
+    static constexpr bool PERM = true, HOOK = false; const bf16_t* YG; bf16_t* YA; const float* bias;
     DI void operator()(const Acc& acc, const Unit& u, int wr, int wc, int fr, int fq) const {
         const int row0 = u.pm * BM + wr * 64 + fr, col0 = u.pn * BM + wc * 32 + 8 * fq;
         f32x4 bv[2][2];
@@ -320,14 +326,14 @@
                 const f32x4 v0 = acc[g >> 2][bj][g & 3][0] + bv[bj][0], v1 = acc[g >> 2][bj][g & 3][1] + bv[bj][1];
                 u32x4 w; w.x = pk2(bflo(y.x) * sigmoidf_(v0[0]), bfhi(y.x) * sigmoidf_(v0[1])); w.y = pk2(bflo(y.y) * sigmoidf_(v0[2]), bfhi(y.y) * sigmoidf_(v0[3]));
                 w.z = pk2(bflo(y.z) * sigmoidf_(v1[0]), bfhi(y.z) * sigmoidf_(v1[1])); w.w = pk2(bflo(y.w) * sigmoidf_(v1[2]), bfhi(y.w) * sigmoidf_(v1[3]));
-                *(u32x4*)(YA + off + bj * HALF) = w; }
+                *(u32x4*)(YA + (size_t)(row0 + (g >> 2) * HALF + (g & 3) * 16) * DM + col0 + bj * HALF) = w; }
             cur[0] = nxt[0]; cur[1] = nxt[1];
         }
 #undef EG_LOAD
     }
 };
 template <int IDX> struct EpiBranch {
-    static constexpr bool PERM = true; const bf16_t* GATE; float* MF; bf16_t* MB;
+    static constexpr bool PERM = true, HOOK = false; const bf16_t* GATE; float* MF; bf16_t* MB;
     DI void operator()(const Acc& acc, const Unit& u, int wr, int wc, int fr, int fq) const {
         const int row0 = u.pm * BM + wr * 64 + fr, col0 = u.pn * BM + wc * 32 + 8 * fq;
         u32x2 gcur[2], gnxt[2]; u32x4 mcur[2], mnxt[2];
@@ -355,6 +361,36 @@
 #undef EB_LOAD
     }
 };
+struct EpiBranchAll {
+    static constexpr bool PERM = true, HOOK = true; const unsigned char* GATE; bf16_t* MB;
+    DI void hook(Acc& acc, const Unit& u, int seg, int wr, int wc, int fr, int fq) const {
+        const int row0 = u.pm * BM + wr * 64 + fr, col0 = u.pn * BM + wc * 32 + 8 * fq;
+        const unsigned lo = (seg == 1) ? 1u : 0u;
+#pragma unroll
+        for (int g = 0; g < 8; ++g) { const size_t go = (size_t)(row0 + (g >> 2) * HALF + (g & 3) * 16) * NGATE + seg * DM + col0;
+#pragma unroll
+            for (int bj = 0; bj < 2; ++bj) { const u32x2 qa = *(const u32x2*)(GATE + go + bj * HALF), qb = *(const u32x2*)(GATE + go + DM + bj * HALF);
+#pragma unroll
+                for (int e = 0; e < 4; ++e) { unsigned a0 = (qa.x >> (8 * e)) & 255u, a1 = (qa.y >> (8 * e)) & 255u, b0 = (qb.x >> (8 * e)) & 255u, b1 = (qb.y >> (8 * e)) & 255u;
+                    a0 = a0 < lo ? lo : a0; a1 = a1 < lo ? lo : a1; b0 = b0 < 1u ? 1u : b0; b1 = b1 < 1u ? 1u : b1;
+                    acc[g >> 2][bj][g & 3][0][e] *= (float)a0 * __builtin_amdgcn_rcpf((float)b0);
+                    acc[g >> 2][bj][g & 3][1][e] *= (float)a1 * __builtin_amdgcn_rcpf((float)b1); } }
+            asm volatile("" ::: "memory"); }
+    }
+    DI void operator()(Acc& acc, const Unit& u, int wr, int wc, int fr, int fq) const {
+        if (u.seg < 2) { hook(acc, u, u.seg, wr, wc, fr, fq); return; }
+        const int row0 = u.pm * BM + wr * 64 + fr, col0 = u.pn * BM + wc * 32 + 8 * fq;
+#pragma unroll
+        for (int g = 0; g < 8; ++g) { const int row = row0 + (g >> 2) * HALF + (g & 3) * 16;
+#pragma unroll
+            for (int bj = 0; bj < 2; ++bj) { const u32x2 qc = *(const u32x2*)(GATE + (size_t)row * NGATE + 2 * DM + col0 + bj * HALF); constexpr float I255 = 1.0f / 255.0f;
+                f32x4 v0 = acc[g >> 2][bj][g & 3][0] * I255, v1 = acc[g >> 2][bj][g & 3][1] * I255;
+#pragma unroll
+                for (int e = 0; e < 4; ++e) { unsigned c0 = (qc.x >> (8 * e)) & 255u, c1 = (qc.y >> (8 * e)) & 255u; c0 = c0 < 1u ? 1u : c0; c1 = c1 < 1u ? 1u : c1; v0[e] *= (float)c0; v1[e] *= (float)c1; }
+                u32x4 w; w.x = pk2(v0[0], v0[1]); w.y = pk2(v0[2], v0[3]); w.z = pk2(v1[0], v1[1]); w.w = pk2(v1[2], v1[3]);
+                *(u32x4*)(MB + (size_t)row * DM + col0 + bj * HALF) = w; } }
+    }
+};
 }
 
 DI void transpose_item(const float* W, int ldw, int K, bf16_t* WT, LAS float* scr, int k0, int nsrc0, int ndst0, int lane) {
@@ -569,7 +605,7 @@
                 for (int i = 0; i < 16; ++i) { const float o = O[dt][i] * inv - X[(dt * 16 + i) * 64 + lane]; O[dt][i] = o; ss += o * o; }
             ss += __shfl_xor(ss, 32);
             const float rn = (1.0f / sqrtf(ss * (1.0f / 128.0f) + 1e-6f)) * (1.0f - lambda_init);
-            bf16_t* op = YB + (size_t)rowq * DATT + hd * 128;
+            bf16_t* op = YB + (size_t)rowq * DM + hd * 128;
 #pragma unroll
             for (int dt = 0; dt < 4; ++dt)
 #pragma unroll
@@ -738,7 +774,7 @@
             y[2 * j + 1] = bfhi(bgv[j]) * (w0b * bfhi(c0[j]) * bfhi(x0[j]) + w1b * bfhi(c1[j]) * bfhi(x1[j]) + w2b * bfhi(c2[j]) * bfhi(x2[j]));
         }
         u32x4 w; w.x = pk2(y[0], y[1]); w.y = pk2(y[2], y[3]); w.z = pk2(y[4], y[5]); w.w = pk2(y[6], y[7]);
-        *(u32x4*)(YC + o) = w;
+        *(u32x4*)(YC + (size_t)row * DM + ch) = w;
     }
 }
 
@@ -848,9 +884,7 @@
             conv_matrix(ARG_IN(19) + (size_t)l * DM * NGATE, NGATE, DM, NGATE, wc + (size_t)DIN * DM, 0, gw, NGW, scr, lane);
             conv_matrix(ARG_IN(13) + (size_t)l * DSSM * DSSM, DSSM, DSSM, DSSM, (bf16_t*)(ws + WS_WGLU + l * SZ_WGLU), 0, gw, NGW, scr, lane);
             bf16_t* wb = (bf16_t*)(ws + WS_WBR + l * SZ_WBR); const float* wbs = ARG_IN(18) + (size_t)l * DM * DM;
-            conv_matrix(wbs, DM, DSSM, DM, wb, 0, gw, NGW, scr, lane);
-            conv_matrix(wbs + (size_t)DSSM * DM, DM, DATT, DM, wb + (size_t)DM * DSSM, 0, gw, NGW, scr, lane);
-            conv_matrix(wbs + (size_t)(DSSM + DATT) * DM, DM, DCONV, DM, wb + (size_t)DM * (DSSM + DATT), 0, gw, NGW, scr, lane);
+            conv_matrix(wbs, DM, DM, DM, wb, 0, gw, NGW, scr, lane);
             conv_matrix(ARG_IN(21) + (size_t)l * DM * DM, DM, DM, DM, (bf16_t*)(ws + WS_WOUT + l * SZ_WOUT), 0, gw, NGW, scr, lane);
         }
         float* COS = (float*)(ws + WS_ROPE); float* SIN = COS + SEQ * 32;
@@ -881,11 +915,11 @@
         for (int rep_ = 0; rep_ < REP_S5; ++rep_) { IDS(); unsigned char* ws = ARG_WS();
           s5_pass1(lds, (const float*)(ws + WS_U), (float*)(ws + WS_SE), ARG_IN(5) + (size_t)l * 4096, ARG_IN(6) + (size_t)l * 4096, ARG_IN(7) + (size_t)l * 64,
                    ARG_IN(8) + (size_t)l * 32768, ARG_IN(9) + (size_t)l * 32768, gw, NGW);
-          conv_phase((const bf16_t*)(ws + WS_BG), (const bf16_t*)(ws + WS_CG), (const bf16_t*)(ws + WS_XV), ARG_IN(17) + (size_t)l * 3 * DCONV, (bf16_t*)(ws + WS_YC), gt, NT); }
+          conv_phase((const bf16_t*)(ws + WS_BG), (const bf16_t*)(ws + WS_CG), (const bf16_t*)(ws + WS_XV), ARG_IN(17) + (size_t)l * 3 * DCONV, (bf16_t*)(ws + WS_YA) + (DSSM + DATT), gt, NT); }
         GSYNC();
         for (int rep_ = 0; rep_ < REP_ATT; ++rep_) { unsigned char* ws = ARG_WS(); const float lambda_init = 0.8f - 0.6f * expf(-0.3f * (float)l);
           const int vcu = (G % 8 == 0) ? (bid % 8) * (G / 8) + bid / 8 : bid;
-          attn_phase(lds, (const bf16_t*)(ws + WS_Q), (const bf16_t*)(ws + WS_K), (const bf16_t*)(ws + WS_V), (bf16_t*)(ws + WS_YB), ARG_IN(15) + (size_t)l * 256, ARG_IN(16) + (size_t)l * 128, lambda_init, vcu, G); }
+          attn_phase(lds, (const bf16_t*)(ws + WS_Q), (const bf16_t*)(ws + WS_K), (const bf16_t*)(ws + WS_V), (bf16_t*)(ws + WS_YA) + DSSM, ARG_IN(15) + (size_t)l * 256, ARG_IN(16) + (size_t)l * 128, lambda_init, vcu, G); }
         for (int rep_ = 0; rep_ < REP_S5; ++rep_) { IDS(); unsigned char* ws = ARG_WS();
           s5_pass2(lds, (const float*)(ws + WS_U), (const float*)(ws + WS_SE), (bf16_t*)(ws + WS_YG), ARG_IN(5) + (size_t)l * 4096, ARG_IN(6) + (size_t)l * 4096, ARG_IN(7) + (size_t)l * 64,
                    ARG_IN(8) + (size_t)l * 32768, ARG_IN(9) + (size_t)l * 32768, ARG_IN(10) + (size_t)l * 32768, ARG_IN(11) + (size_t)l * 32768, ARG_IN(12) + (size_t)l * DSSM, gw, NGW); }
@@ -894,11 +928,7 @@
           pg8::EpiGLU E{(const bf16_t*)(ws + WS_YG), (bf16_t*)(ws + WS_YA), ARG_IN(14) + (size_t)l * DSSM}; pg8::gemm_phase(lds, g, S, E); }
         GSYNC();
         { unsigned char* ws = ARG_WS(); const bf16_t* wb = (const bf16_t*)(ws + WS_WBR + (size_t)l * SZ_WBR); pg8::StaticOrder S; S.init(M, DM, G, bid);
-          pg8::Gemm g{(const bf16_t*)(ws + WS_YA), wb, M, DM, DSSM}; pg8::EpiBranch<0> E{(const bf16_t*)(ws + WS_GATE), (float*)(ws + WS_MF), (bf16_t*)(ws + WS_MB)}; pg8::gemm_phase(lds, g, S, E); }
-        { unsigned char* ws = ARG_WS(); const bf16_t* wb = (const bf16_t*)(ws + WS_WBR + (size_t)l * SZ_WBR); pg8::StaticOrder S; S.init(M, DM, G, bid);
-          pg8::Gemm g{(const bf16_t*)(ws + WS_YB), wb + (size_t)DM * DSSM, M, DM, DATT}; pg8::EpiBranch<1> E{(const bf16_t*)(ws + WS_GATE), (float*)(ws + WS_MF), (bf16_t*)(ws + WS_MB)}; pg8::gemm_phase(lds, g, S, E); }
-        { unsigned char* ws = ARG_WS(); const bf16_t* wb = (const bf16_t*)(ws + WS_WBR + (size_t)l * SZ_WBR); pg8::StaticOrder S; S.init(M, DM, G, bid);
-          pg8::Gemm g{(const bf16_t*)(ws + WS_YC), wb + (size_t)DM * (DSSM + DATT), M, DM, DCONV}; pg8::EpiBranch<2> E{(const bf16_t*)(ws + WS_GATE), (float*)(ws + WS_MF), (bf16_t*)(ws + WS_MB)}; pg8::gemm_phase(lds, g, S, E); }
+          pg8::Gemm g{(const bf16_t*)(ws + WS_YA), wb, M, DM, DM}; pg8::EpiBranchAll E{(const unsigned char*)(ws + WS_GATE), (bf16_t*)(ws + WS_MB)}; pg8::BranchOrder BO{S}; pg8::gemm_phase<pg8::EpiBranchAll, pg8::BranchOrder>(lds, g, BO, E); }
         GSYNC();
         { unsigned char* ws = ARG_WS(); pg8::Gemm g{(const bf16_t*)(ws + WS_MB), (const bf16_t*)(ws + WS_WOUT + (size_t)l * SZ_WOUT), M, DM, DM}; pg8::StaticOrder S; S.init(M, DM, G, bid);
           pg8::EpiResid<false> E{(const void*)(ws + WS_X), (bf16_t*)(ws + WS_X), 1.0f}; pg8::gemm_phase(lds, g, S, E); }
```

Result: no change. 3.949 ms (-0.4%).
